# Kernel tuning notes

Hardware: AMD Instinct MI355X
Metric: run time of the kernel (lower is better)

Reference implementation:

```python
"""One inference step of a hybrid streaming encoder trunk (DEPTH layers), run for two request groups that share the same weights.

Layer: x += W_o( g_A * P_A(HGRN2(h)) + g_B * P_B(FoX(h)) ), h = RMSNorm(x); then x += W2 relu(W1 RMSNorm(x))^2.
All token-mixer inputs and both branch gates come from ONE combined input projection of h.
Both mixers are per-frame causal, which is stricter than the chunk-causal requirement.
The HGRN2 recurrence runs in blocks of CHUNK frames, and each frame still reads only state from frames at or before itself.
Forgetting attention is swept in 128-query blocks over the prompt.

Inputs:
  x_prompt        (BATCH, SEQ, D_MODEL)       first SEQ frames of BATCH new streams (positions 0..SEQ-1)
  x_sample        (DEC_BATCH, DEC_SEQ, D_MODEL) next frames of DEC_BATCH running streams (positions PAST_LEN..)
  cache_fox_k     (DEPTH, DEC_BATCH, PAST_LEN, H_B, DH_B)  cached FoX keys
  cache_fox_v     (DEPTH, DEC_BATCH, PAST_LEN, H_B, DH_B)  cached FoX values
  cache_fox_logf  (DEPTH, DEC_BATCH, PAST_LEN, H_B)        cached per-row, per-head log forget values
  state_hgrn      (DEPTH, DEC_BATCH, H_A, DK_A, DV_A)      HGRN2 recurrent state
  weights (see setup_inputs)

Returns the tuple
  (y_prompt   (BATCH, SEQ, D_MODEL),
   y_sample   (DEC_BATCH, DEC_SEQ, D_MODEL),
   new_k_p    (DEPTH, BATCH, SEQ, H_B, DH_B),
   new_v_p    (DEPTH, BATCH, SEQ, H_B, DH_B),
   new_lf_p   (DEPTH, BATCH, SEQ, H_B),
   new_S_p    (DEPTH, BATCH, H_A, DK_A, DV_A),
   new_k_s    (DEPTH, DEC_BATCH, DEC_SEQ, H_B, DH_B),
   new_v_s    (DEPTH, DEC_BATCH, DEC_SEQ, H_B, DH_B),
   new_lf_s   (DEPTH, DEC_BATCH, DEC_SEQ, H_B),
   new_S_s    (DEPTH, DEC_BATCH, H_A, DK_A, DV_A))
"""
import jax, jax.numpy as jnp
from jax import lax
import numpy as np

D_MODEL = 2048
BATCH = 2
SEQ = 4096
DEPTH = 1
DEC_BATCH = 32
DEC_SEQ = 32
PAST_LEN = 4096

CHUNK = 64
Q_BLOCK = 128
H_A = 8
DK_A = 128
DV_A = 128
W_A = H_A * DK_A
WV_A = H_A * DV_A
H_B = 8
DH_B = 128
W_B = H_B * DH_B
D_FF = 4 * D_MODEL
N_BRANCH = 2
EPS = 1e-6
FOX_FORGET_BIAS = 2.0
IN_SIZES = (W_A, W_A, WV_A, WV_A, W_B, W_B, W_B, H_B, N_BRANCH * D_MODEL)
N_IN = W_A * 2 + WV_A * 2 + W_B * 3 + H_B + N_BRANCH * D_MODEL


def _in_splits():
    return [int(v) for v in np.cumsum(IN_SIZES)[:-1]]


def rmsnorm(x, g):
    xf = x.astype(jnp.float32)
    y = xf * lax.rsqrt(jnp.mean(xf * xf, axis=-1, keepdims=True) + EPS)
    return (y * g.astype(jnp.float32)).astype(x.dtype)


def _gla_block(S, blk):
    q, k, v, lf = blk
    C = q.shape[1]
    b = jnp.cumsum(lf, axis=1)
    causal = jnp.tril(jnp.ones((C, C), dtype=bool))
    diff = b[:, :, None] - b[:, None, :]
    decay = jnp.exp(jnp.where(causal[None, :, :, None, None], diff, -jnp.inf))
    attn = jnp.einsum('bthd,bshd,btshd->bths', q, k, decay)
    o = (jnp.einsum('bthd,bhde->bthe', q * jnp.exp(b), S)
         + jnp.einsum('bths,bshe->bthe', attn, v))
    b_end = b[:, -1]
    S_new = (jnp.exp(b_end)[..., None] * S
             + jnp.einsum('bshd,bshe->bhde', k * jnp.exp(b_end[:, None] - b), v))
    return S_new, o


def hgrn2_mix(S0, q, k, v, lf):
    B, L = q.shape[0], q.shape[1]
    if L <= CHUNK:
        return _gla_block(S0, (q, k, v, lf))
    n = L // CHUNK
    def blocks(a):
        return jnp.moveaxis(a.reshape((B, n, CHUNK) + a.shape[2:]), 1, 0)
    S_new, o = lax.scan(_gla_block, S0, (blocks(q), blocks(k), blocks(v), blocks(lf)))
    o = jnp.moveaxis(o, 0, 1).reshape((B, L) + o.shape[3:])
    return S_new, o


def fox_attend(q, cq, qpos, k, v, ck, kpos):
    s = jnp.einsum('bthd,bshd->bhts', q, k).astype(jnp.float32) * (DH_B ** -0.5)
    s = s + jnp.moveaxis(cq, 2, 1)[..., None] - jnp.moveaxis(ck, 2, 1)[:, :, None, :]
    mask = kpos[None, :] <= qpos[:, None]
    p = jax.nn.softmax(jnp.where(mask[None, None], s, -jnp.inf), axis=-1)
    return jnp.einsum('bhts,bshd->bthd', p.astype(v.dtype), v)


def fox_prompt(q, k, v, lf):
    B, L = q.shape[0], q.shape[1]
    c = jnp.cumsum(lf, axis=1)
    pos = jnp.arange(L)
    nb = L // Q_BLOCK
    qb = jnp.moveaxis(q.reshape(B, nb, Q_BLOCK, H_B, DH_B), 1, 0)
    cb = jnp.moveaxis(c.reshape(B, nb, Q_BLOCK, H_B), 1, 0)
    pb = pos.reshape(nb, Q_BLOCK)
    o = lax.map(lambda a: fox_attend(a[0], a[1], a[2], k, v, c, pos), (qb, cb, pb))
    return jnp.moveaxis(o, 0, 1).reshape(B, L, H_B, DH_B)


def fox_sample(q, k, v, lf, ck, cv, clf):
    P = ck.shape[1]
    T = q.shape[1]
    k_all = jnp.concatenate([ck, k], axis=1)
    v_all = jnp.concatenate([cv, v], axis=1)
    c_all = jnp.cumsum(jnp.concatenate([clf.astype(jnp.float32), lf], axis=1), axis=1)
    kpos = jnp.arange(P + T)
    return fox_attend(q, c_all[:, P:], P + jnp.arange(T), k_all, v_all, c_all, kpos)


def _layer(x, S0, past, norm1, w_in, b_fox_f, lb, gnorm_a, w_pa, w_pb, w_o, norm2, w1, w2):
    B, L, _ = x.shape
    h = rmsnorm(x, norm1)
    proj = h @ w_in
    a_q, a_f, a_i, a_g, b_q, b_k, b_v, b_fl, gate = jnp.split(proj, _in_splits(), axis=-1)
    fa = lb + (1.0 - lb) * jax.nn.sigmoid(a_f.astype(jnp.float32))
    lf_a = jnp.log(fa).reshape(B, L, H_A, DK_A)
    qa = jax.nn.silu(a_q).reshape(B, L, H_A, DK_A)
    ka = (1.0 - fa).reshape(B, L, H_A, DK_A)
    va = a_i.reshape(B, L, H_A, DV_A)
    S_new, oa = hgrn2_mix(S0, qa, ka, va, lf_a)
    oa = rmsnorm(oa, gnorm_a) * jax.nn.silu(a_g.astype(jnp.float32)).reshape(B, L, H_A, DV_A)
    oa = oa.reshape(B, L, WV_A).astype(x.dtype)
    qb = b_q.reshape(B, L, H_B, DH_B)
    kb = b_k.reshape(B, L, H_B, DH_B)
    vb = b_v.reshape(B, L, H_B, DH_B)
    lf_b = jax.nn.log_sigmoid(b_fl.astype(jnp.float32) + b_fox_f.astype(jnp.float32))
    if past is None:
        ob = fox_prompt(qb, kb, vb, lf_b)
    else:
        ob = fox_sample(qb, kb, vb, lf_b, past[0], past[1], past[2])
    ob = ob.reshape(B, L, W_B).astype(x.dtype)
    g = jax.nn.sigmoid(gate.astype(jnp.float32)).astype(x.dtype)
    g_a, g_b = jnp.split(g, 2, axis=-1)
    merged = g_a * (oa @ w_pa) + g_b * (ob @ w_pb)
    x = x + merged @ w_o
    u = jnp.square(jax.nn.relu(rmsnorm(x, norm2) @ w1))
    x = x + u @ w2
    return x, S_new, kb, vb, lf_b


def setup_inputs(seed: int = 0) -> dict:
    key = jax.random.key(seed)
    ks = jax.random.split(key, 20)
    f32 = jnp.float32
    def nrm(k, shape, scale):
        return jax.random.normal(k, shape, f32) * scale
    return {
        'x_prompt': nrm(ks[0], (BATCH, SEQ, D_MODEL), 1.0),
        'x_sample': nrm(ks[1], (DEC_BATCH, DEC_SEQ, D_MODEL), 1.0),
        'cache_fox_k': nrm(ks[2], (DEPTH, DEC_BATCH, PAST_LEN, H_B, DH_B), 1.0),
        'cache_fox_v': nrm(ks[3], (DEPTH, DEC_BATCH, PAST_LEN, H_B, DH_B), 1.0),
        'cache_fox_logf': jax.nn.log_sigmoid(nrm(ks[4], (DEPTH, DEC_BATCH, PAST_LEN, H_B), 1.0) + FOX_FORGET_BIAS),
        'state_hgrn': nrm(ks[5], (DEPTH, DEC_BATCH, H_A, DK_A, DV_A), 0.5),
        'norm1': 1.0 + nrm(ks[6], (DEPTH, D_MODEL), 0.01),
        'w_in': nrm(ks[7], (DEPTH, D_MODEL, N_IN), D_MODEL ** -0.5),
        'b_fox_f': FOX_FORGET_BIAS + nrm(ks[8], (DEPTH, H_B), 0.1),
        'lb_logits': nrm(ks[9], (DEPTH + 1, W_A), 0.1),
        'gnorm_a': 1.0 + nrm(ks[10], (DEPTH, DV_A), 0.01),
        'w_pa': nrm(ks[11], (DEPTH, WV_A, D_MODEL), WV_A ** -0.5),
        'w_pb': nrm(ks[12], (DEPTH, W_B, D_MODEL), W_B ** -0.5),
        'w_o': nrm(ks[13], (DEPTH, D_MODEL, D_MODEL), D_MODEL ** -0.5),
        'norm2': 1.0 + nrm(ks[14], (DEPTH, D_MODEL), 0.01),
        'w1': nrm(ks[15], (DEPTH, D_MODEL, D_FF), D_MODEL ** -0.5),
        'w2': nrm(ks[16], (DEPTH, D_FF, D_MODEL), D_FF ** -0.5),
        'norm_f': 1.0 + nrm(ks[17], (D_MODEL,), 0.01),
    }


def reference(x_prompt, x_sample, cache_fox_k, cache_fox_v, cache_fox_logf, state_hgrn,
              norm1, w_in, b_fox_f, lb_logits, gnorm_a, w_pa, w_pb, w_o, norm2, w1, w2, norm_f):
    lower = jnp.cumsum(jax.nn.softmax(lb_logits.astype(jnp.float32), axis=0), axis=0)
    xp, xs = x_prompt, x_sample
    kp_l, vp_l, lfp_l, Sp_l, ks_l, vs_l, lfs_l, Ss_l = [], [], [], [], [], [], [], []
    for l in range(DEPTH):
        wts = (norm1[l], w_in[l], b_fox_f[l], lower[l], gnorm_a[l], w_pa[l], w_pb[l],
               w_o[l], norm2[l], w1[l], w2[l])
        S0 = jnp.zeros((xp.shape[0], H_A, DK_A, DV_A), jnp.float32)
        xp, Sp, kp, vp, lfp = _layer(xp, S0, None, *wts)
        xs, Ss, ks, vs, lfs = _layer(xs, state_hgrn[l],
                                     (cache_fox_k[l], cache_fox_v[l], cache_fox_logf[l]), *wts)
        kp_l.append(kp); vp_l.append(vp); lfp_l.append(lfp); Sp_l.append(Sp)
        ks_l.append(ks); vs_l.append(vs); lfs_l.append(lfs); Ss_l.append(Ss)
    y_prompt = rmsnorm(xp, norm_f)
    y_sample = rmsnorm(xs, norm_f)
    return (y_prompt, y_sample,
            jnp.stack(kp_l), jnp.stack(vp_l), jnp.stack(lfp_l), jnp.stack(Sp_l),
            jnp.stack(ks_l), jnp.stack(vs_l), jnp.stack(lfs_l), jnp.stack(Ss_l))
```

## Files before the change

### kernel.hip

```cpp
#include <hip/hip_runtime.h>
#include <cstdio>
#include <cstdint>

constexpr int D_MODEL = 2048, SEQ = 4096, NB_P = 2, NB_S = 32, T_S = 32, PAST = 4096;
constexpr int MP = NB_P * SEQ;
constexpr int MS = NB_S * T_S;
constexpr int MROWS = MP + MS;
constexpr int NH = 8, DH = 128, W1K = 1024;
constexpr int D_FF = 8192;
constexpr int N_IN = 11272;
constexpr int N_INP = 11264;
constexpr int COL_FL = 7168;
constexpr int CHK = 32;
constexpr int NCH = SEQ / CHK;
constexpr int NU_P = NB_P * NH * NCH;
constexpr int NU_S = NB_S * NH;
constexpr int NU = NU_P + NU_S;
constexpr int SKV_S = PAST + T_S;
constexpr float EPS = 1e-6f;
constexpr float LOG2E = 1.4426950408889634f;
constexpr float QSCALE = 0.08838834764831845f * LOG2E;

#define GAS __attribute__((address_space(1)))
#define LAS __attribute__((address_space(3)))
#define DI __device__ __forceinline__
typedef unsigned short bf16;
typedef unsigned char uchar;
typedef short bf16x8 __attribute__((ext_vector_type(8)));
typedef short s16x4 __attribute__((ext_vector_type(4)));
typedef float f32x2 __attribute__((ext_vector_type(2)));
typedef float f32x4 __attribute__((ext_vector_type(4)));
typedef float f32x16 __attribute__((ext_vector_type(16)));
typedef unsigned u32x2 __attribute__((ext_vector_type(2)));
typedef unsigned u32x4 __attribute__((ext_vector_type(4)));
typedef __bf16 nbf2 __attribute__((ext_vector_type(2)));

DI unsigned pk2(float lo, float hi) { f32x2 x = {lo, hi}; nbf2 y = __builtin_convertvector(x, nbf2); return __builtin_bit_cast(unsigned, y); }
DI float bf_lo(unsigned u) { return __uint_as_float(u << 16); }
DI float bf_hi(unsigned u) { return __uint_as_float(u & 0xffff0000u); }
DI float fexp2(float x) { return __builtin_amdgcn_exp2f(x); }
DI float fexp(float x) { return __builtin_amdgcn_exp2f(x * LOG2E); }
DI float frcp(float x) { return __builtin_amdgcn_rcpf(x); }
DI float flog(float x) { return __builtin_amdgcn_logf(x) * 0.6931471805599453f; }
DI float fsigmoid(float x) { return frcp(1.0f + fexp(-x)); }
DI float fsilu(float x) { return x * fsigmoid(x); }
DI float wave_sum(float v) {
#pragma unroll
    for (int o = 1; o < 64; o <<= 1) v += __shfl_xor(v, o);
    return v;
}
#define MFMA32(a, b, c) __builtin_amdgcn_mfma_f32_32x32x16_bf16((a), (b), (c), 0, 0, 0)

DI unsigned off_a(unsigned row, unsigned ch) { return 2048u * (row >> 3) + 512u * (ch >> 2) + 64u * (row & 7u) + 16u * ((ch & 3u) ^ ((row >> 2) & 3u)); }
struct FragAddr { unsigned row_e, row_o, trn0, trn1, trp0, trp1; };
DI FragAddr make_frag_addr(int lane) {
    FragAddr a; const unsigned r = lane & 31, h = lane >> 5, blk = (lane >> 4) & 1, q = (lane & 15) >> 2, p = lane & 3;
    a.row_e = off_a(r, h); a.row_o = off_a(r, 2 + h);
    const unsigned ch = 2 * blk + (p >> 1);
    a.trn0 = off_a(8 * h + q, ch) + 8 * (p & 1); a.trn1 = off_a(8 * h + q + 4, ch) + 8 * (p & 1);
    a.trp0 = off_a(4 * h + q, ch) + 8 * (p & 1); a.trp1 = off_a(4 * h + q + 8, ch) + 8 * (p & 1);
    return a;
}
DI bf16x8 frag_row(LAS uchar* img, const FragAddr& fa, int R0, int s) { return *(LAS bf16x8*)(img + ((s & 1) ? fa.row_o : fa.row_e) + 256 * R0 + 512 * (s >> 1)); }
template <bool PERM> DI bf16x8 frag_tr(LAS uchar* img, const FragAddr& fa, int K0, int c, int ks) {
    const int imm = 256 * K0 + 4096 * ks + 512 * c;
    const s16x4 lo = __builtin_amdgcn_ds_read_tr16_b64_v4i16((LAS s16x4*)(img + (PERM ? fa.trp0 : fa.trn0) + imm));
    const s16x4 hi = __builtin_amdgcn_ds_read_tr16_b64_v4i16((LAS s16x4*)(img + (PERM ? fa.trp1 : fa.trn1) + imm));
    return (bf16x8){lo[0], lo[1], lo[2], lo[3], hi[0], hi[1], hi[2], hi[3]};
}
DI bf16x8 pack_acc(const f32x16& x, int s) {
    u32x4 p;
    p[0] = pk2(x[8 * s + 0], x[8 * s + 1]); p[1] = pk2(x[8 * s + 2], x[8 * s + 3]); p[2] = pk2(x[8 * s + 4], x[8 * s + 5]); p[3] = pk2(x[8 * s + 6], x[8 * s + 7]);
    return __builtin_bit_cast(bf16x8, p);
}

constexpr size_t MiB = 1u << 20;
constexpr size_t WS_CTL = 0, CTL_ZERO_BYTES = 1 * MiB;
constexpr size_t WS_WIN = 2 * MiB;
constexpr size_t WS_WPA = 46 * MiB, WS_WPB = 50 * MiB;
constexpr size_t WS_WO = 54 * MiB;
constexpr size_t WS_W1 = 62 * MiB;
constexpr size_t WS_W2 = 94 * MiB;
constexpr size_t WS_H = 126 * MiB;
constexpr size_t WS_QA = 162 * MiB, WS_VA = 180 * MiB, WS_GA = 198 * MiB, WS_QB = 216 * MiB, WS_KB = 234 * MiB, WS_VB = 252 * MiB;
constexpr size_t WS_LFA = 270 * MiB;
constexpr size_t WS_G = 306 * MiB;
constexpr size_t WS_LFB = 378 * MiB;
constexpr size_t WS_LB = 379 * MiB;
constexpr size_t WS_C2P = 380 * MiB;
constexpr size_t WS_C2S = 381 * MiB;
constexpr size_t WS_DEC = 386 * MiB;
constexpr size_t WS_DS = 388 * MiB;
constexpr size_t WS_SP = 532 * MiB;
constexpr size_t WS_OA = 596 * MiB, WS_OB = 614 * MiB;
constexpr size_t WS_T1 = 632 * MiB;
constexpr size_t WS_MG = 704 * MiB;
constexpr size_t WS_X1 = 740 * MiB;
constexpr size_t WS_U = 812 * MiB;
constexpr size_t WS_END = 956 * MiB;
constexpr int CW_BAR = 4096;
constexpr size_t OUT_Y = 0, OUT_KP = (size_t)MROWS * 2048, OUT_VP = OUT_KP + (size_t)MP * 1024, OUT_LFP = OUT_VP + (size_t)MP * 1024, OUT_SP = OUT_LFP + (size_t)MP * 8,
                 OUT_KS = OUT_SP + (size_t)NB_P * NH * 128 * 128, OUT_VS = OUT_KS + (size_t)MS * 1024, OUT_LFS = OUT_VS + (size_t)MS * 1024, OUT_SS = OUT_LFS + (size_t)MS * 8,
                 OUT_END = OUT_SS + (size_t)NB_S * NH * 128 * 128;
constexpr int NWAVES = 8;
constexpr int RING_OFF = 0, RING_BYTES = 131072;
constexpr int LDSCTL_OFF = RING_BYTES, MISC_OFF = LDSCTL_OFF + 320;
constexpr int SCR_OFF = RING_BYTES + 1024;
constexpr int QIMG_OFF = SCR_OFF + 8192;
constexpr int LDS_BYTES = 163840;

#define RLX_AGENT __ATOMIC_RELAXED, __HIP_MEMORY_SCOPE_AGENT
namespace pg8 {
#define PG8_LAS __attribute__((address_space(3)))
typedef unsigned short bf16_t;
typedef short bf16x8 __attribute__((ext_vector_type(8)));
typedef float f32x4 __attribute__((ext_vector_type(4)));
typedef unsigned u32x4 __attribute__((ext_vector_type(4)));
constexpr int BM = 256, BK = 64, HALF = 128, HTB = HALF * BK * 2  , STAGE_BYTES = 8 * HTB, NXCD = 8, WGM = 8;

__host__ __device__ __forceinline__ int lds_byte(int r, int c) { const int st = (r >> 4) * 2 + (c >> 5), rr = r & 15, cc = c & 31, ob = rr * 64 + cc * 2; return st * 1024 + (ob ^ (((ob >> 9) & 1) << 5)); }
__host__ __device__ __forceinline__ void stage_rc(int b, int& R, int& C) { const int st = b / 1024, sb = b % 1024, swz = sb ^ (((sb >> 9) & 1) << 5); R = (st >> 1) * 16 + swz / 64; C = (st & 1) * 32 + (swz % 64) / 2; }
__host__ __device__ __forceinline__ int perm32(int rho) { const int n = rho >> 4, i = rho & 15; return 8 * (i >> 2) + 4 * n + (i & 3); }

struct Unit { int pm, pn, k0, nt, ks; };
struct Gemm { const bf16_t* A; const bf16_t* Bt; int M, N, K; };

struct StaticOrder {
    int nM, nN, nwg, G, c;
    __host__ __device__ __forceinline__ void init(int M, int N, int G_, int c_) { nM = M / BM; nN = N / BM; nwg = nM * nN; G = G_; c = c_; }
    __host__ __device__ __forceinline__ void map(int wgid, int& pm, int& pn) const {
        { const int q = nwg / NXCD, r = nwg % NXCD, xcd = wgid % NXCD, off = wgid / NXCD; wgid = (xcd < r ? xcd * (q + 1) : r * (q + 1) + (xcd - r) * q) + off; }
        const int nig = WGM * nN, gid = wgid / nig, fm = gid * WGM, gsz = (nM - fm) < WGM ? (nM - fm) : WGM;
        pm = fm + ((wgid % nig) % gsz); pn = (wgid % nig) / gsz;
    }
    __host__ __device__ __forceinline__ bool next(int i, Unit& u) const {
        const long L = (long)i * G + c; if (L >= nwg) return false;
        int pm, pn; map((int)L, pm, pn);
        u = Unit{pm, pn, 0, 0, -1}; return true;
    }
    __device__ __forceinline__ void a_ready(const Unit&) const {}
    __device__ __forceinline__ void done(const Unit&) const {}
};


template <class Epi, class Sched, bool ALIGN_EPI = false, bool SP2 = false>
__device__ __forceinline__ void gemm_phase(PG8_LAS unsigned char* lds, const Gemm g, const Sched& S, const Epi& E) {
    const int tid = threadIdx.x, wid = __builtin_amdgcn_readfirstlane(tid >> 6), lane = tid & 63, wr = wid >> 2, wc = wid & 3, fr = lane & 15, fq = lane >> 4;
    const int K = g.K;
    unsigned voffA[2], voffB[2];
#pragma unroll
    for (int i = 0; i < 2; ++i) { int R, C; stage_rc(tid * 16 + i * 8192, R, C); const int Rb = Epi::PERM ? ((R & ~31) + perm32(R & 31)) : R;
        voffA[i] = (unsigned)(R * K + C) * 2u; voffB[i] = (unsigned)(Rb * K + C) * 2u; }
    const size_t kstep = (size_t)(BK * 2);
    const size_t hstep = (size_t)HALF * K * 2;
    const size_t tstep = 2 * hstep;
    const unsigned ldsw = (unsigned)wid * 1024u;
    const int aoff = lds_byte(wr * 64 + fr, fq * 8), boff = lds_byte(wc * 32 + fr, fq * 8);
#define PG8_SA(b, h) (((b) * 2 + (h)) * HTB)
#define PG8_SB(b, h) ((4 + (b) * 2 + (h)) * HTB)
#define PG8_STAGE(bufoff, gbase, voff) do { _Pragma("unroll") for (int _i = 0; _i < 2; ++_i) \
        __builtin_amdgcn_global_load_lds((const unsigned*)((const char*)(gbase) + (voff)[_i]), (PG8_LAS unsigned*)(lds + (bufoff) + ldsw + _i * 8192), 16, 0, 0); } while (0)
#define PG8_LDA(dst, b, h) do { _Pragma("unroll") for (int m = 0; m < 4; ++m) _Pragma("unroll") for (int k = 0; k < 2; ++k) dst[m][k] = *(const PG8_LAS bf16x8*)(lds + PG8_SA(b, h) + aoff + m * 2048 + k * 1024); } while (0)
#define PG8_LDB(dst, b, h) do { _Pragma("unroll") for (int n = 0; n < 2; ++n) _Pragma("unroll") for (int k = 0; k < 2; ++k) dst[n][k] = *(const PG8_LAS bf16x8*)(lds + PG8_SB(b, h) + boff + n * 2048 + k * 1024); } while (0)
#define PG8_MMA(ai, bj, At, Bt) do { __builtin_amdgcn_s_setprio(1); _Pragma("unroll") for (int m = 0; m < 4; ++m) _Pragma("unroll") for (int n = 0; n < 2; ++n) _Pragma("unroll") for (int k = 0; k < 2; ++k) \
        acc[ai][bj][m][n] = __builtin_amdgcn_mfma_f32_16x16x32_bf16(Bt[n][k], At[m][k], acc[ai][bj][m][n], 0, 0, 0); __builtin_amdgcn_s_setprio(0); } while (0)
#define PG8_WAIT_V(n) asm volatile("s_waitcnt vmcnt(" #n ")" ::: "memory")
#define PG8_WAIT_L(n) asm volatile("s_waitcnt lgkmcnt(" #n ")" ::: "memory")
#define PG8_BAR __builtin_amdgcn_s_barrier()
#define PG8_SCHED __builtin_amdgcn_sched_barrier(0)
    Unit cur, nxt; int ui = 0;
    if (!S.next(0, cur)) return;
    f32x4 acc[2][2][4][2];
#pragma unroll
    for (int a = 0; a < 2; ++a)
#pragma unroll
        for (int b = 0; b < 2; ++b)
#pragma unroll
            for (int m = 0; m < 4; ++m)
#pragma unroll
                for (int n = 0; n < 2; ++n) acc[a][b][m][n] = (f32x4){0.f, 0.f, 0.f, 0.f};
    bf16x8 At[4][2], B0[2][2], B1[2][2];
    const char* cA = (const char*)g.A + (size_t)cur.pm * tstep + (size_t)cur.k0 * kstep; const char* cB = (const char*)g.Bt + (size_t)cur.pn * tstep + (size_t)cur.k0 * kstep;
    S.a_ready(cur);
    if constexpr (SP2) {
        PG8_STAGE(PG8_SB(0, 0), cB, voffB); PG8_STAGE(PG8_SB(0, 1), cB + hstep, voffB); PG8_STAGE(PG8_SA(0, 0), cA, voffA); PG8_STAGE(PG8_SA(0, 1), cA + hstep, voffA);
        if (wr == 1) PG8_BAR;
        PG8_WAIT_V(2); PG8_BAR;
        PG8_STAGE(PG8_SB(1, 0), cB + kstep, voffB); PG8_STAGE(PG8_SA(1, 0), cA + kstep, voffA); PG8_STAGE(PG8_SB(1, 1), cB + hstep + kstep, voffB);
        PG8_WAIT_V(6); PG8_BAR;
    } else {
        PG8_STAGE(PG8_SB(0, 0), cB, voffB); PG8_STAGE(PG8_SA(0, 0), cA, voffA); PG8_STAGE(PG8_SB(0, 1), cB + hstep, voffB); PG8_STAGE(PG8_SA(0, 1), cA + hstep, voffA);
        if (wr == 1) PG8_BAR;
        PG8_WAIT_V(4); PG8_BAR;
        PG8_STAGE(PG8_SB(1, 0), cB + kstep, voffB); PG8_STAGE(PG8_SA(1, 0), cA + kstep, voffA); PG8_STAGE(PG8_SB(1, 1), cB + hstep + kstep, voffB);
        PG8_WAIT_V(6); PG8_BAR;
    }
    for (;;) {
        const bool has_next = S.next(ui + 1, nxt);
        const char* nA = has_next ? (const char*)g.A + (size_t)nxt.pm * tstep + (size_t)nxt.k0 * kstep : cA; const char* nB = has_next ? (const char*)g.Bt + (size_t)nxt.pn * tstep + (size_t)nxt.k0 * kstep : cB;
        const int nt = cur.nt ? cur.nt : K / BK;
        for (int t = 0; t < nt; t += 2) {
            if constexpr (Epi::MID) { if (t == E.tmid(cur)) E.mid(acc, cur, wr, wc, fr, fq); }
            const bool last = (t == nt - 2);
            const char* a1 = cA + (size_t)(t + 1) * kstep;
            const char* a2 = last ? nA : cA + (size_t)(t + 2) * kstep; const char* b2 = last ? nB : cB + (size_t)(t + 2) * kstep;
            const char* a3 = a2 + kstep; const char* b3 = b2 + kstep;
            if (last && has_next) S.a_ready(nxt);
            if constexpr (SP2) {
            PG8_LDB(B0, 0, 0); PG8_LDB(B1, 0, 1); PG8_SCHED; PG8_LDA(At, 0, 0); PG8_STAGE(PG8_SA(1, 1), a1 + hstep, voffA);
            PG8_WAIT_V(8); PG8_WAIT_L(0); PG8_BAR; PG8_MMA(0, 0, At, B0); PG8_MMA(0, 1, At, B1); PG8_BAR; PG8_SCHED;
            PG8_LDA(At, 0, 1); PG8_STAGE(PG8_SB(0, 0), b2, voffB); PG8_STAGE(PG8_SB(0, 1), b2 + hstep, voffB); PG8_STAGE(PG8_SA(0, 0), a2, voffA);
            PG8_WAIT_V(8); PG8_WAIT_L(0); PG8_BAR; PG8_MMA(1, 0, At, B0); PG8_MMA(1, 1, At, B1); PG8_BAR; PG8_SCHED;
            PG8_LDB(B0, 1, 0); PG8_LDB(B1, 1, 1); PG8_SCHED; PG8_LDA(At, 1, 0); PG8_STAGE(PG8_SA(0, 1), a2 + hstep, voffA);
            PG8_WAIT_V(8); PG8_WAIT_L(0); PG8_BAR; PG8_MMA(0, 0, At, B0); PG8_MMA(0, 1, At, B1); PG8_BAR; PG8_SCHED;
            PG8_LDA(At, 1, 1); PG8_STAGE(PG8_SB(1, 0), b3, voffB); PG8_STAGE(PG8_SB(1, 1), b3 + hstep, voffB); PG8_STAGE(PG8_SA(1, 0), a3, voffA);
            PG8_WAIT_V(8); PG8_WAIT_L(0); PG8_BAR; PG8_MMA(1, 0, At, B0); PG8_MMA(1, 1, At, B1); PG8_BAR; PG8_SCHED;
            } else {
            PG8_LDB(B0, 0, 0); PG8_SCHED; PG8_LDA(At, 0, 0); PG8_STAGE(PG8_SA(1, 1), a1 + hstep, voffA);
            PG8_WAIT_L(8); PG8_BAR; PG8_WAIT_L(0); PG8_MMA(0, 0, At, B0); PG8_BAR; PG8_SCHED;
            PG8_LDB(B1, 0, 1); PG8_STAGE(PG8_SB(0, 0), b2, voffB);
            PG8_BAR; PG8_WAIT_L(0); PG8_MMA(0, 1, At, B1); PG8_BAR;
            PG8_LDA(At, 0, 1); PG8_STAGE(PG8_SA(0, 0), a2, voffA);
            PG8_BAR; PG8_WAIT_L(0); PG8_MMA(1, 0, At, B0); PG8_BAR; PG8_SCHED;
            PG8_STAGE(PG8_SB(0, 1), b2 + hstep, voffB);
            PG8_WAIT_V(6); PG8_BAR; PG8_MMA(1, 1, At, B1); PG8_BAR;
            PG8_LDB(B0, 1, 0); PG8_SCHED; PG8_LDA(At, 1, 0); PG8_STAGE(PG8_SA(0, 1), a2 + hstep, voffA);
            PG8_WAIT_L(8); PG8_BAR; PG8_WAIT_L(0); PG8_MMA(0, 0, At, B0); PG8_BAR; PG8_SCHED;
            PG8_LDB(B1, 1, 1); PG8_STAGE(PG8_SB(1, 0), b3, voffB);
            PG8_BAR; PG8_WAIT_L(0); PG8_MMA(0, 1, At, B1); PG8_BAR;
            PG8_LDA(At, 1, 1); PG8_STAGE(PG8_SA(1, 0), a3, voffA);
            PG8_BAR; PG8_WAIT_L(0); PG8_MMA(1, 0, At, B0); PG8_BAR; PG8_SCHED;
            PG8_STAGE(PG8_SB(1, 1), b3 + hstep, voffB);
            PG8_WAIT_V(6); PG8_BAR; PG8_MMA(1, 1, At, B1); PG8_BAR;
            }
        }
        if constexpr (ALIGN_EPI) { if (wr == 0) PG8_BAR; }
        if constexpr (!Epi::AFTER_DRAIN) { E(acc, cur, wr, wc, fr, fq); S.done(cur); }
        if (!has_next) break;
#pragma unroll
        for (int a = 0; a < 2; ++a)
#pragma unroll
            for (int b = 0; b < 2; ++b)
#pragma unroll
                for (int m = 0; m < 4; ++m)
#pragma unroll
                    for (int n = 0; n < 2; ++n) acc[a][b][m][n] = (f32x4){0.f, 0.f, 0.f, 0.f};
        cur = nxt; cA = nA; cB = nB; ++ui;
        if constexpr (ALIGN_EPI) { if (wr == 1) PG8_BAR; }
    }
    PG8_WAIT_V(0);
    if constexpr (!ALIGN_EPI) { if (wr == 0) PG8_BAR; }
    PG8_BAR;
    if constexpr (Epi::AFTER_DRAIN) { E.fused(acc, cur, wr, wc, fr, fq, lds, wid, lane); S.done(cur); }
#undef PG8_SA
#undef PG8_SB
#undef PG8_STAGE
#undef PG8_LDA
#undef PG8_LDB
#undef PG8_MMA
#undef PG8_WAIT_V
#undef PG8_WAIT_L
#undef PG8_BAR
#undef PG8_SCHED
}
}

namespace pg8 {
DI void unpack8(const u32x4 w, float (&f)[8]) { f[0] = bf_lo(w[0]); f[1] = bf_hi(w[0]); f[2] = bf_lo(w[1]); f[3] = bf_hi(w[1]); f[4] = bf_lo(w[2]); f[5] = bf_hi(w[2]); f[6] = bf_lo(w[3]); f[7] = bf_hi(w[3]); }

struct EpiInProj {
    static constexpr bool PERM = true, AFTER_DRAIN = false, MID = false;
    uchar* ws; float* out;
    DI void operator()(const f32x4 (&acc)[2][2][4][2], const Unit& u0, int wr, int wc, int fr, int fq) const {
        Unit u = u0; asm volatile("" : "+s"(u.pm), "+s"(u.pn));
        { int ln; asm volatile("v_mbcnt_lo_u32_b32 %0, -1, 0\n\tv_mbcnt_hi_u32_b32 %0, -1, %0" : "=v"(ln)); fr = ln & 15; fq = ln >> 4; }
        const int grp = u.pn < 28 ? (u.pn >> 2) : 7;
        const int ld = (grp == 7) ? 4096 : 1024;
        const int cg0 = ((grp == 7) ? (u.pn - 28) : (u.pn & 3)) * BM + wc * 32 + 8 * fq;
        const size_t oboff = grp == 0 ? WS_QA : grp == 1 ? WS_LFA : grp == 2 ? WS_VA : grp == 3 ? WS_GA : grp == 4 ? WS_QB : grp == 5 ? WS_KB : grp == 6 ? WS_VB : WS_G;
        uchar* ob = ws + oboff;
        float* of = out + ((grp == 5) ? ((u.pm < 32) ? OUT_KP : OUT_KS - (size_t)MP * 1024) : ((u.pm < 32) ? OUT_VP : OUT_VS - (size_t)MP * 1024));
        float lb[2][8];
#pragma unroll
        for (int bj = 0; bj < 2; ++bj)
#pragma unroll
            for (int e = 0; e < 8; ++e) lb[bj][e] = 0.f;
        if (grp == 1) { const float* LB = (const float*)(ws + WS_LB);
#pragma unroll
            for (int bj = 0; bj < 2; ++bj) { const f32x4 a = *(const f32x4*)(LB + cg0 + bj * HALF), b = *(const f32x4*)(LB + cg0 + bj * HALF + 4);
                lb[bj][0] = a[0]; lb[bj][1] = a[1]; lb[bj][2] = a[2]; lb[bj][3] = a[3]; lb[bj][4] = b[0]; lb[bj][5] = b[1]; lb[bj][6] = b[2]; lb[bj][7] = b[3]; }
        }
#pragma unroll
        for (int ai = 0; ai < 2; ++ai)
#pragma unroll
            for (int m = 0; m < 4; ++m) {
                const size_t roff = (size_t)(u.pm * BM + wr * 64 + fr + ai * HALF + m * 16) * ld + cg0;
#pragma unroll
                for (int bj = 0; bj < 2; ++bj) {
                    float v[8];
#pragma unroll
                    for (int e = 0; e < 4; ++e) { v[e] = acc[ai][bj][m][0][e]; v[4 + e] = acc[ai][bj][m][1][e]; }
                    if (grp == 5 || grp == 6) { *(f32x4*)(of + roff + bj * HALF) = acc[ai][bj][m][0]; *(f32x4*)(of + roff + bj * HALF + 4) = acc[ai][bj][m][1]; }
                    if (grp == 0 || grp == 3) {
#pragma unroll
                        for (int e = 0; e < 8; ++e) v[e] = fsilu(v[e]);
                    } else if (grp == 1) {
#pragma unroll
                        for (int e = 0; e < 8; ++e) { const float s = fsigmoid(v[e]); v[e] = flog(lb[bj][e] + (1.0f - lb[bj][e]) * s); }
                    } else if (grp == 4) {
#pragma unroll
                        for (int e = 0; e < 8; ++e) v[e] *= QSCALE;
                    } else if (grp == 7) {
#pragma unroll
                        for (int e = 0; e < 8; ++e) v[e] = fsigmoid(v[e]);
                    }
                    if (grp == 1) { float* p = (float*)ob + roff + bj * HALF; *(f32x4*)p = (f32x4){v[0], v[1], v[2], v[3]}; *(f32x4*)(p + 4) = (f32x4){v[4], v[5], v[6], v[7]}; }
                    else { u32x4 w; w[0] = pk2(v[0], v[1]); w[1] = pk2(v[2], v[3]); w[2] = pk2(v[4], v[5]); w[3] = pk2(v[6], v[7]); *(u32x4*)((bf16*)ob + roff + bj * HALF) = w; }
                }
            }
    }
};

template <int MODE> struct EpiMix {
    static constexpr bool PERM = true, AFTER_DRAIN = false, MID = false;
    const bf16* G; float* T1; bf16* O; int ld;
    DI void operator()(const f32x4 (&acc)[2][2][4][2], const Unit& u, int wr, int wc, int fr, int fq) const {
        const int row0 = u.pm * BM + wr * 64 + fr, col0 = u.pn * BM + wc * 32 + 8 * fq;
#pragma unroll
        for (int ai = 0; ai < 2; ++ai)
#pragma unroll
            for (int m = 0; m < 4; ++m) {
                const int r = row0 + ai * HALF + m * 16;
#pragma unroll
                for (int bj = 0; bj < 2; ++bj) {
                    const int c = col0 + bj * HALF;
                    float v[8];
#pragma unroll
                    for (int e = 0; e < 4; ++e) { v[e] = acc[ai][bj][m][0][e]; v[4 + e] = acc[ai][bj][m][1][e]; }
                    if (MODE == 0) {
                        float g[8]; unpack8(*(const u32x4*)(G + (size_t)r * 4096 + c), g);
                        float* t = T1 + (size_t)r * 2048 + c;
                        *(f32x4*)t = (f32x4){v[0] * g[0], v[1] * g[1], v[2] * g[2], v[3] * g[3]}; *(f32x4*)(t + 4) = (f32x4){v[4] * g[4], v[5] * g[5], v[6] * g[6], v[7] * g[7]};
                    } else if (MODE == 1) {
                        float g[8]; unpack8(*(const u32x4*)(G + (size_t)r * 4096 + 2048 + c), g);
                        const float* t = T1 + (size_t)r * 2048 + c; const f32x4 t0 = *(const f32x4*)t, t1 = *(const f32x4*)(t + 4);
                        u32x4 w; w[0] = pk2(t0[0] + v[0] * g[0], t0[1] + v[1] * g[1]); w[1] = pk2(t0[2] + v[2] * g[2], t0[3] + v[3] * g[3]);
                        w[2] = pk2(t1[0] + v[4] * g[4], t1[1] + v[5] * g[5]); w[3] = pk2(t1[2] + v[6] * g[6], t1[3] + v[7] * g[7]);
                        *(u32x4*)(O + (size_t)r * 2048 + c) = w;
                    } else {
#pragma unroll
                        for (int e = 0; e < 8; ++e) { const float t = fmaxf(v[e], 0.f); v[e] = t * t; }
                        u32x4 w; w[0] = pk2(v[0], v[1]); w[1] = pk2(v[2], v[3]); w[2] = pk2(v[4], v[5]); w[3] = pk2(v[6], v[7]);
                        *(u32x4*)(O + (size_t)r * ld + c) = w;
                    }
                }
            }
    }
};

struct SplitOrder {
    StaticOrder full; int nN, KT, KS;
    __device__ __forceinline__ void init(int N, int K, int G, int c, int KS_) { full.init(MP, N, G, c); nN = N / BM; KT = K / BK; KS = KS_; }
    __device__ __forceinline__ bool next(int i, Unit& u) const {
        const int L = i * full.G + full.c, nsp = (MS / BM) * nN * KS;
        if (L >= full.nwg + nsp) return false;
        const bool isfull = L < full.nwg;
        int pmf, pnf; full.map(isfull ? L : 0, pmf, pnf);
        const int s = isfull ? 0 : L - full.nwg, ks = s % KS, tile = s / KS, ntk = KT / KS;
        u = Unit{isfull ? pmf : MP / BM + tile / nN, isfull ? pnf : tile % nN, isfull ? 0 : ks * ntk, isfull ? 0 : ntk, isfull ? -1 : ks};
        return true;
    }
    __device__ __forceinline__ void a_ready(const Unit&) const {}
    __device__ __forceinline__ void done(const Unit&) const {}
};
struct EpiResid {
    static constexpr bool PERM = false, AFTER_DRAIN = false, MID = false;
    const float* base; float* out; float* slab;
    DI void operator()(const f32x4 (&acc)[2][2][4][2], const Unit& u, int wr, int wc, int fr, int fq) const {
        const int row0 = u.pm * BM + wr * 64 + fr, col0 = u.pn * BM + wc * 32 + 4 * fq;
        if (u.ks < 0) {
#pragma unroll
            for (int ai = 0; ai < 2; ++ai)
#pragma unroll
                for (int m = 0; m < 4; ++m) { const size_t off = (size_t)(row0 + ai * HALF + m * 16) * 2048 + col0;
#pragma unroll
                    for (int bj = 0; bj < 2; ++bj)
#pragma unroll
                        for (int n = 0; n < 2; ++n) { const f32x4 b = *(const f32x4*)(base + off + bj * HALF + n * 16); *(f32x4*)(out + off + bj * HALF + n * 16) = b + acc[ai][bj][m][n]; } }
        } else {
            float* sl = slab + (size_t)u.ks * ((size_t)MS * 2048) - (size_t)MP * 2048;
#pragma unroll
            for (int ai = 0; ai < 2; ++ai)
#pragma unroll
                for (int m = 0; m < 4; ++m) { const size_t off = (size_t)(row0 + ai * HALF + m * 16) * 2048 + col0;
#pragma unroll
                    for (int bj = 0; bj < 2; ++bj)
#pragma unroll
                        for (int n = 0; n < 2; ++n) *(f32x4*)(sl + off + bj * HALF + n * 16) = acc[ai][bj][m][n]; }
        }
    }
};
}
#define XB_TMO      128
#define XB_XCNT(j)  (256  + 64 * (j))
#define XB_XSUB(j)  (1280 + 64 * (j))
#define XB_XGEN(j)  (2304 + 64 * (j))
#define XB_TOP      3328
#define XB_TOPGEN   3392
#define XCD_BAR_WORDS 3456
#define XB_SPIN_CAP (1u << 18)

__device__ __forceinline__ unsigned xb_ld(unsigned* p)              { return __hip_atomic_load(p, __ATOMIC_RELAXED, __HIP_MEMORY_SCOPE_AGENT); }
__device__ __forceinline__ unsigned xb_add(unsigned* p, unsigned v) { return __hip_atomic_fetch_add(p, v, __ATOMIC_RELAXED, __HIP_MEMORY_SCOPE_AGENT); }
__device__ __forceinline__ unsigned xb_xcc_id() { return (unsigned)__builtin_amdgcn_s_getreg((3 << 11) | 20) & 0xFu; }
#define XB_SPIN(cond, bar) do { unsigned _sp = 0; while (cond) { __builtin_amdgcn_s_sleep(1); \
    if ((++_sp & 255u) == 0u) { if (xb_ld(&(bar)[XB_TMO])) break; if (_sp > XB_SPIN_CAP) { atomicAdd(&(bar)[XB_TMO], 1u); break; } } } } while (0)

struct XcdBarrier {
    unsigned* bar; unsigned x;
    volatile LAS unsigned* st;
};

__device__ __forceinline__ XcdBarrier xcd_barrier_post(unsigned* bar, volatile LAS unsigned* st) {
    XcdBarrier b; b.bar = bar; b.x = xb_xcc_id(); b.st = st;
    if (threadIdx.x == 0) (void)xb_add(&bar[XB_XCNT(b.x)], 1u);
    return b;
}
__device__ __forceinline__ void xcd_barrier_complete(unsigned* bar, unsigned x, unsigned& nloc, unsigned& nx) {
    const unsigned G = gridDim.x * gridDim.y * gridDim.z;
    unsigned sum, cnt, mine, sp = 0u;
    for (;;) {
        sum = 0u; cnt = 0u; mine = 0u;
#pragma unroll
        for (unsigned j = 0; j < 16; ++j) { const unsigned c = xb_ld(&bar[XB_XCNT(j)]); sum += c; cnt += (c > 0u) ? 1u : 0u; mine = (j == x) ? c : mine; }
        if (sum == G) break;
        __builtin_amdgcn_s_sleep(1);
        if ((++sp & 255u) == 0u) { if (xb_ld(&bar[XB_TMO])) break; if (sp > XB_SPIN_CAP) { atomicAdd(&bar[XB_TMO], 1u); break; } }
    }
    nloc = mine > 0u ? mine : 1u; nx = cnt > 0u ? cnt : 1u;
}

__device__ __forceinline__ void xcd_barrier(const XcdBarrier& b) {
    asm volatile("s_waitcnt vmcnt(0)" ::: "memory");
    __syncthreads();
    if (threadIdx.x == 0) {
        unsigned* bar = b.bar;
        __builtin_amdgcn_s_waitcnt(0);
        unsigned nloc = b.st[0], nx = b.st[1];
        if (nloc == 0u) { xcd_barrier_complete(bar, b.x, nloc, nx); b.st[0] = nloc; b.st[1] = nx; }
        const unsigned old = xb_add(&bar[XB_XSUB(b.x)], 1u);
        const unsigned gen = old / nloc;
        if (old + 1u == (gen + 1u) * nloc) {
            __builtin_amdgcn_fence(__ATOMIC_RELEASE, "agent");
            asm volatile("s_waitcnt vmcnt(0)" ::: "memory");
            const unsigned og = xb_add(&bar[XB_TOP], 1u);
            const unsigned tg = og / nx;
            if (og + 1u == (tg + 1u) * nx) xb_add(&bar[XB_TOPGEN], 1u);
            else XB_SPIN(xb_ld(&bar[XB_TOPGEN]) == tg, bar);
            __builtin_amdgcn_fence(__ATOMIC_ACQUIRE, "agent");
            xb_add(&bar[XB_XGEN(b.x)], 1u);
            asm volatile("s_waitcnt vmcnt(0)" ::: "memory");
        } else {
            XB_SPIN(xb_ld(&bar[XB_XGEN(b.x)]) == gen, bar);
            __builtin_amdgcn_fence(__ATOMIC_ACQUIRE, "agent");
            asm volatile("s_waitcnt vmcnt(0)" ::: "memory");
        }
    }
    __syncthreads();
}


struct Frame {
    LAS uchar* lds;
    int tid, lane, wave, G, bid;
    const float *x_p, *x_s, *ck, *cv, *clf, *st0, *norm1, *w_in, *b_fox, *lb_logits, *gnorm, *w_pa, *w_pb, *w_o, *norm2, *w1, *w2, *norm_f;
    float* out; uchar* ws;
};
template <class T> DI T* wsp(const Frame& F, size_t off) { return (T*)(F.ws + off); }
DI const float* xrow(const Frame& F, int row) { return row < MP ? F.x_p + (size_t)row * D_MODEL : F.x_s + (size_t)(row - MP) * D_MODEL; }

DI void p0_transpose_item(const float* W, int ldw, int K, bf16* WT, int nblk, int shift_from, int shift, LAS uchar* img, const FragAddr& fa, int item, int lane) {
    const int kb = item / nblk, nb = item % nblk, k0 = 64 * kb, n0 = 64 * nb, n0s = n0 + (n0 >= shift_from ? shift : 0);
    const float* src = W + (size_t)(k0 + (lane >> 4)) * ldw + n0s + 4 * (lane & 15);
    f32x4 r[16];
#pragma unroll
    for (int i = 0; i < 16; ++i) r[i] = *(const f32x4*)(src + (size_t)(4 * i) * ldw);
#pragma unroll
    for (int i = 0; i < 16; ++i) *(LAS u32x2*)(img + off_a((unsigned)(4 * i + (lane >> 4)), (unsigned)((lane & 15) >> 1)) + 8 * (lane & 1)) = (u32x2){pk2(r[i][0], r[i][1]), pk2(r[i][2], r[i][3])};
    bf16* dst = WT + (size_t)(n0 + (lane & 31)) * K + k0 + 8 * (lane >> 5);
#pragma unroll
    for (int c = 0; c < 2; ++c)
#pragma unroll
        for (int ks = 0; ks < 4; ++ks) { const bf16x8 v = frag_tr<false>(img, fa, 0, c, ks); *(bf16x8*)(dst + (size_t)(32 * c) * K + 16 * ks) = v; }
}
template <bool WITH_FL> DI void rms_row_bf16(const Frame& F, const float* xr, const float* g, bf16* orow, int row) {
    const f32x4* xv = (const f32x4*)xr + F.lane; const f32x4* gv = (const f32x4*)g + F.lane;
    f32x4 v[8]; float s = 0.f;
#pragma unroll
    for (int j = 0; j < 8; ++j) { v[j] = xv[64 * j]; s += (v[j][0] * v[j][0] + v[j][1] * v[j][1]) + (v[j][2] * v[j][2] + v[j][3] * v[j][3]); }
    const float rstd = 1.0f / sqrtf(wave_sum(s) * (1.0f / D_MODEL) + EPS);
    u32x2* o8 = (u32x2*)orow + F.lane;
#pragma unroll
    for (int j = 0; j < 8; ++j) { v[j] = v[j] * rstd * gv[64 * j]; o8[64 * j] = (u32x2){pk2(v[j][0], v[j][1]), pk2(v[j][2], v[j][3])}; }
    if (WITH_FL) {
        float mine = 0.f;
#pragma unroll
        for (int c = 0; c < 8; ++c) {
            float a = 0.f;
#pragma unroll
            for (int j = 0; j < 8; ++j) { const f32x4 w = *((const LAS f32x4*)(F.lds + RING_OFF) + c * 512 + 64 * j + F.lane); a += (v[j][0] * w[0] + v[j][1] * w[1]) + (v[j][2] * w[2] + v[j][3] * w[3]); }
            const float t = wave_sum(a); if (F.lane == c) mine = t;
            asm volatile("" ::: "memory");
        }
        if (F.lane < 8) {
            const float z = mine + F.b_fox[F.lane];
            const float ls = fminf(z, 0.f) - log1pf(expf(-fabsf(z)));
            wsp<float>(F, WS_LFB)[(size_t)row * 8 + F.lane] = ls;
            if (row < MP) F.out[OUT_LFP + (size_t)row * 8 + F.lane] = ls; else F.out[OUT_LFS + (size_t)(row - MP) * 8 + F.lane] = ls;
        }
    }
}
DI void p0_prologue(const Frame& F) {
    LAS uchar* img = F.lds + RING_OFF + F.wave * 16384;
    const FragAddr fa = make_frag_addr(F.lane);
    const int gw = F.bid * NWAVES + F.wave, NGW = F.G * NWAVES;
    { const int gid = F.bid * 512 + F.tid; if (gid < W1K) { const float a = F.lb_logits[gid], b = F.lb_logits[W1K + gid]; wsp<float>(F, WS_LB)[gid] = 1.0f / (1.0f + expf(b - a)); } }
    for (int idx = F.tid; idx < D_MODEL * 2; idx += NWAVES * 64) { const int k = idx >> 1, hf = idx & 1; const f32x4 w = *(const f32x4*)(F.w_in + (size_t)k * N_IN + COL_FL + 4 * hf);
        LAS float* t = (LAS float*)(F.lds + RING_OFF) + (4 * hf) * D_MODEL + k; t[0] = w[0]; t[D_MODEL] = w[1]; t[2 * D_MODEL] = w[2]; t[3 * D_MODEL] = w[3]; }
    __syncthreads();
    for (int m = gw; m < MROWS; m += NGW) rms_row_bf16<true>(F, xrow(F, m), F.norm1, wsp<bf16>(F, WS_H) + (size_t)m * D_MODEL, m);
    __syncthreads();
    constexpr int I_IN = (D_MODEL / 64) * (N_INP / 64), I_PA = (W1K / 64) * (D_MODEL / 64), I_O = (D_MODEL / 64) * (D_MODEL / 64), I_1 = (D_MODEL / 64) * (D_FF / 64), I_2 = (D_FF / 64) * (D_MODEL / 64);
    constexpr int NITEMS = I_IN + 2 * I_PA + I_O + I_1 + I_2;
    for (int it = gw; it < NITEMS; it += NGW) {
        int r = it;
        if (r < I_IN) { p0_transpose_item(F.w_in, N_IN, D_MODEL, wsp<bf16>(F, WS_WIN), N_INP / 64, COL_FL, 8, img, fa, r, F.lane); continue; } r -= I_IN;
        if (r < I_PA) { p0_transpose_item(F.w_pa, D_MODEL, W1K, wsp<bf16>(F, WS_WPA), D_MODEL / 64, 1 << 30, 0, img, fa, r, F.lane); continue; } r -= I_PA;
        if (r < I_PA) { p0_transpose_item(F.w_pb, D_MODEL, W1K, wsp<bf16>(F, WS_WPB), D_MODEL / 64, 1 << 30, 0, img, fa, r, F.lane); continue; } r -= I_PA;
        if (r < I_O) { p0_transpose_item(F.w_o, D_MODEL, D_MODEL, wsp<bf16>(F, WS_WO), D_MODEL / 64, 1 << 30, 0, img, fa, r, F.lane); continue; } r -= I_O;
        if (r < I_1) { p0_transpose_item(F.w1, D_FF, D_MODEL, wsp<bf16>(F, WS_W1), D_FF / 64, 1 << 30, 0, img, fa, r, F.lane); continue; } r -= I_1;
        p0_transpose_item(F.w2, D_MODEL, D_FF, wsp<bf16>(F, WS_W2), D_MODEL / 64, 1 << 30, 0, img, fa, r, F.lane);
    }
}

DI void scan_rows(const float* src, int n, float (&carry)[8], float* dst, size_t dstride, int j0, int lane) {
    for (int i0 = 0; i0 < n; i0 += 64) {
        const int j = i0 + lane; const bool ok = j < n;
        float v[8];
        { f32x4 a = {0.f, 0.f, 0.f, 0.f}, b = {0.f, 0.f, 0.f, 0.f}; if (ok) { a = *(const f32x4*)(src + (size_t)j * 8); b = *(const f32x4*)(src + (size_t)j * 8 + 4); }
          v[0] = a[0]; v[1] = a[1]; v[2] = a[2]; v[3] = a[3]; v[4] = b[0]; v[5] = b[1]; v[6] = b[2]; v[7] = b[3]; }
#pragma unroll
        for (int h = 0; h < 8; ++h) {
#pragma unroll
            for (int o = 1; o < 64; o <<= 1) { const float t = __shfl_up(v[h], o); if (lane >= o) v[h] += t; }
            v[h] += carry[h];
            carry[h] = __shfl(v[h], 63);
            if (ok) dst[(size_t)h * dstride + j0 + j] = v[h] * LOG2E;
        }
    }
}
DI void sum_rows(const float* src, int n, float (&tot)[8], int lane) {
    float a[8];
#pragma unroll
    for (int h = 0; h < 8; ++h) a[h] = 0.f;
#pragma unroll 1
    for (int j0 = 0; j0 < n; j0 += 512) {
        f32x4 x[8], y[8];
#pragma unroll
        for (int i = 0; i < 8; ++i) { const float* p = src + (size_t)(j0 + 64 * i + lane) * 8; x[i] = *(const f32x4*)p; y[i] = *(const f32x4*)(p + 4); }
#pragma unroll
        for (int i = 0; i < 8; ++i) { a[0] += x[i][0]; a[1] += x[i][1]; a[2] += x[i][2]; a[3] += x[i][3]; a[4] += y[i][0]; a[5] += y[i][1]; a[6] += y[i][2]; a[7] += y[i][3]; }
    }
#pragma unroll
    for (int h = 0; h < 8; ++h) tot[h] = wave_sum(a[h]);
}
DI void p2_scans(const Frame& F) {
    const int gw = F.bid * NWAVES + F.wave;
    if (gw >= (NB_P + NB_S) * 8) return;
    const int sq = gw >> 3, seg = gw & 7;
    float carry[8];
    const float* lfb = wsp<float>(F, WS_LFB);
    if (sq < NB_P) { const float* src = lfb + (size_t)sq * SEQ * 8;
        sum_rows(src, seg * 512, carry, F.lane);
        scan_rows(src + (size_t)seg * 512 * 8, 512, carry, wsp<float>(F, WS_C2P) + (size_t)sq * 8 * SEQ, SEQ, seg * 512, F.lane); }
    else { const int b = sq - NB_P; float* dst = wsp<float>(F, WS_C2S) + (size_t)b * 8 * SKV_S; const float* src = F.clf + (size_t)b * PAST * 8;
        sum_rows(src, seg * 512, carry, F.lane);
        scan_rows(src + (size_t)seg * 512 * 8, 512, carry, dst, SKV_S, seg * 512, F.lane);
        if (seg == 7) scan_rows(lfb + (size_t)(MP + b * T_S) * 8, T_S, carry, dst, SKV_S, PAST, F.lane); }
}

DI void unit_rc(int u, int& row0, int& head) { if (u < NU_P) { const int bh = u >> 7, c = u & 127; row0 = (bh >> 3) * SEQ + c * CHK; head = bh & 7; } else { const int su = u - NU_P; row0 = MP + (su >> 3) * T_S; head = su & 7; } }
constexpr int HG_QT = 0, HG_KT = 8192, HG_KP = 16384, HG_V = 24576, HG_SP = 32768;
template <bool WRITE_DEC> DI void hgrn_prep(const Frame& F, int u, int tl, LAS uchar* base) {
    int row0, head; unit_rc(u, row0, head);
    if (tl < 128) {
        const int d = tl;
        const float* lfp = wsp<float>(F, WS_LFA) + (size_t)row0 * W1K + head * DH + d; const bf16* qp = wsp<bf16>(F, WS_QA) + (size_t)row0 * W1K + head * DH + d;
        float lf[CHK], bb[CHK], q[CHK];
#pragma unroll
        for (int t = 0; t < CHK; ++t) { lf[t] = lfp[(size_t)t * W1K]; q[t] = __uint_as_float((unsigned)qp[(size_t)t * W1K] << 16); }
        float b = 0.f;
#pragma unroll
        for (int t = 0; t < CHK; ++t) { b += lf[t]; bb[t] = b; }
        const float bend = b;
#pragma unroll
        for (int t = 0; t < CHK; ++t) {
            const float k = 1.0f - fexp(lf[t]);
            const float qt = q[t] * fexp(bb[t]), kt = k * fexp(-bb[t]), kp = k * fexp(bend - bb[t]);
            const unsigned a = off_a((unsigned)t, (unsigned)(d >> 3)) + (unsigned)(d & 7) * 2u;
            *(LAS unsigned short*)(base + HG_QT + a) = (unsigned short)(pk2(qt, 0.f) & 0xffffu);
            *(LAS unsigned short*)(base + HG_KT + a) = (unsigned short)(pk2(kt, 0.f) & 0xffffu);
            *(LAS unsigned short*)(base + HG_KP + a) = (unsigned short)(pk2(kp, 0.f) & 0xffffu);
        }
        if (WRITE_DEC) wsp<float>(F, WS_DEC)[(size_t)u * DH + d] = fexp(bend);
    } else {
        const int t2 = tl - 128; const bf16* vp = wsp<bf16>(F, WS_VA) + (size_t)row0 * W1K + head * DH;
#pragma unroll
        for (int i = 0; i < 4; ++i) { const int idx = t2 + 128 * i, row = idx >> 4, ch = idx & 15;
            *(LAS u32x4*)(base + HG_V + off_a((unsigned)row, (unsigned)ch)) = *(const u32x4*)(vp + (size_t)row * W1K + ch * 8); }
    }
}
DI void p3_hgrn_local(const Frame& F) {
    const int hw = F.wave >> 2, wl = F.wave & 3, tl = F.tid & 255, lane = F.lane, h = lane >> 5;
    LAS uchar* base = F.lds + RING_OFF + hw * 65536;
    const FragAddr fa = make_frag_addr(lane);
    for (int it = F.bid; it < NU / 2; it += F.G) {
        const int u = 2 * it + hw;
        hgrn_prep<true>(F, u, tl, base);
        __syncthreads();
        float* ds = wsp<float>(F, WS_DS) + (size_t)u * (DH * DH);
        const int dt = wl;
        const bf16x8 a0 = frag_tr<false>(base + HG_KP, fa, 0, dt, 0), a1 = frag_tr<false>(base + HG_KP, fa, 0, dt, 1);
#pragma unroll
        for (int et = 0; et < 4; ++et) {
            f32x16 acc;
#pragma unroll
            for (int i = 0; i < 16; ++i) acc[i] = 0.f;
            acc = MFMA32(a0, frag_tr<false>(base + HG_V, fa, 0, et, 0), acc);
            acc = MFMA32(a1, frag_tr<false>(base + HG_V, fa, 0, et, 1), acc);
#pragma unroll
            for (int i = 0; i < 16; ++i) { const int d = 32 * dt + (i & 3) + 8 * (i >> 2) + 4 * h; ds[(size_t)d * DH + 32 * et + (lane & 31)] = acc[i]; }
        }
        __syncthreads();
    }
}
DI void p4_hgrn_scan(const Frame& F) {
    const int gid = F.bid * 512 + F.tid, NT = F.G * 512;
    const float* DSb = wsp<float>(F, WS_DS); const float* DEC = wsp<float>(F, WS_DEC); bf16* SP = wsp<bf16>(F, WS_SP);
    for (int ch = gid; ch < NB_P * NH * DH * (DH / 2); ch += NT) {
        const int bh = ch >> 13, d = (ch >> 6) & 127, e = (ch & 63) * 2;
        float s0 = 0.f, s1 = 0.f;
        const size_t eo = (size_t)d * DH + e;
#pragma unroll 1
        for (int c0 = 0; c0 < NCH; c0 += 16) {
            f32x2 dv[16]; float dc[16];
#pragma unroll
            for (int j = 0; j < 16; ++j) { const int u = bh * NCH + c0 + j; dv[j] = *(const f32x2*)(DSb + (size_t)u * (DH * DH) + eo); dc[j] = DEC[(size_t)u * DH + d]; }
#pragma unroll
            for (int j = 0; j < 16; ++j) { const int u = bh * NCH + c0 + j;
                *(unsigned*)(SP + (size_t)u * (DH * DH) + eo) = pk2(s0, s1);
                s0 = s0 * dc[j] + dv[j][0]; s1 = s1 * dc[j] + dv[j][1]; }
        }
        *(f32x2*)(F.out + OUT_SP + (size_t)bh * (DH * DH) + eo) = (f32x2){s0, s1};
    }
    for (int i = gid; i < NU_S * DH * DH / 4; i += NT) {
        const int su = i >> 12, r = i & 4095, d = r >> 5;
        const int u = NU_P + su;
        const f32x4 s0 = *(const f32x4*)(F.st0 + (size_t)i * 4), dv = *(const f32x4*)(DSb + (size_t)u * (DH * DH) + (size_t)r * 4); const float dc = DEC[(size_t)u * DH + d];
        *(f32x4*)(F.out + OUT_SS + (size_t)i * 4) = s0 * dc + dv;
    }
}
DI void p5_hgrn_out(const Frame& F) {
    const int hw = F.wave >> 2, wl = F.wave & 3, tl = F.tid & 255, lane = F.lane, h = lane >> 5, t = lane & 31;
    LAS uchar* base = F.lds + RING_OFF + hw * 65536;
    LAS float* red = (LAS float*)(F.lds + SCR_OFF) + hw * 128;
    const FragAddr fa = make_frag_addr(lane);
    for (int it = F.bid; it < NU / 2; it += F.G) {
        const int u = 2 * it + hw;
        int row0, head; unit_rc(u, row0, head);
        hgrn_prep<false>(F, u, tl, base);
        if (u < NU_P) {
            const bf16* sp = wsp<bf16>(F, WS_SP) + (size_t)u * (DH * DH);
#pragma unroll
            for (int i = 0; i < 8; ++i) { const int idx = tl + 256 * i, row = idx >> 4, ch = idx & 15;
                *(LAS u32x4*)(base + HG_SP + off_a((unsigned)row, (unsigned)ch)) = *(const u32x4*)(sp + (size_t)row * DH + ch * 8); }
        } else {
            const float* sp = F.st0 + (size_t)(u - NU_P) * (DH * DH);
#pragma unroll
            for (int i = 0; i < 16; ++i) { const int idx = tl + 256 * i, row = idx >> 5, c4 = idx & 31; const f32x4 v = *(const f32x4*)(sp + (size_t)row * DH + c4 * 4);
                *(LAS u32x2*)(base + HG_SP + off_a((unsigned)row, (unsigned)(c4 >> 1)) + 8 * (c4 & 1)) = (u32x2){pk2(v[0], v[1]), pk2(v[2], v[3])}; }
        }
        __syncthreads();
        const int et = wl;
        bf16x8 qf[8];
#pragma unroll
        for (int ks = 0; ks < 8; ++ks) qf[ks] = frag_row(base + HG_QT, fa, 0, ks);
        f32x16 at, o;
#pragma unroll
        for (int i = 0; i < 16; ++i) { at[i] = 0.f; o[i] = 0.f; }
#pragma unroll
        for (int ks = 0; ks < 8; ++ks) at = MFMA32(frag_row(base + HG_KT, fa, 0, ks), qf[ks], at);
#pragma unroll
        for (int i = 0; i < 16; ++i) { const int s = (i & 3) + 8 * (i >> 2) + 4 * h; at[i] = (s <= t) ? at[i] : 0.f; }
#pragma unroll
        for (int ks = 0; ks < 8; ++ks) o = MFMA32(frag_tr<false>(base + HG_SP, fa, 0, et, ks), qf[ks], o);
        o = MFMA32(frag_tr<true>(base + HG_V, fa, 0, et, 0), pack_acc(at, 0), o);
        o = MFMA32(frag_tr<true>(base + HG_V, fa, 0, et, 1), pack_acc(at, 1), o);
        float ss = 0.f;
#pragma unroll
        for (int i = 0; i < 16; ++i) ss += o[i] * o[i];
        ss += __shfl_xor(ss, 32);
        if (h == 0) red[wl * 32 + t] = ss;
        __syncthreads();
        const float tot = (red[t] + red[32 + t]) + (red[64 + t] + red[96 + t]);
        const float rstd = 1.0f / sqrtf(tot * (1.0f / DH) + EPS);
        const bf16* ga = wsp<bf16>(F, WS_GA) + (size_t)(row0 + t) * W1K + head * DH; bf16* oa = wsp<bf16>(F, WS_OA) + (size_t)(row0 + t) * W1K + head * DH;
#pragma unroll
        for (int g = 0; g < 4; ++g) {
            const int e0 = 32 * et + 8 * g + 4 * h;
            const f32x4 gn = *(const f32x4*)(F.gnorm + e0); const u32x2 gw2 = *(const u32x2*)(ga + e0);
            const float v0 = o[4 * g + 0] * rstd * gn[0] * bf_lo(gw2[0]), v1 = o[4 * g + 1] * rstd * gn[1] * bf_hi(gw2[0]), v2 = o[4 * g + 2] * rstd * gn[2] * bf_lo(gw2[1]), v3 = o[4 * g + 3] * rstd * gn[3] * bf_hi(gw2[1]);
            *(u32x2*)(oa + e0) = (u32x2){pk2(v0, v1), pk2(v2, v3)};
        }
        __syncthreads();
    }
}

template <bool QLDS> DI bool flash_qk(const bool MASK, const bf16x8 (&qf)[8], LAS uchar* qimg, LAS uchar* kimg, int R0, const f32x4 (&ckv)[4], float cq2, int kabs0, int qabs, float& m, float& l, f32x16 (&o)[4], bf16x8& pf0, bf16x8& pf1, int lane, const FragAddr& fa) {
    const int h = lane >> 5;
    f32x16 s;
#pragma unroll
    for (int i = 0; i < 16; ++i) s[i] = 0.f;
#pragma unroll
    for (int ks = 0; ks < 8; ++ks) s = MFMA32(frag_row(kimg, fa, R0, ks), QLDS ? frag_row(qimg, fa, 0, ks) : qf[ks], s);
    float mx = -INFINITY;
#pragma unroll
    for (int g = 0; g < 4; ++g) {
        const f32x4 ck = ckv[g];
#pragma unroll
        for (int e = 0; e < 4; ++e) {
            float v = s[4 * g + e] + (cq2 - ck[e]);
            if (MASK) { const int key = kabs0 + 8 * g + 4 * h + e; v = (key <= qabs) ? v : -INFINITY; }
            s[4 * g + e] = v; mx = fmaxf(mx, v);
        }
    }
    mx = fmaxf(mx, __shfl_xor(mx, 32));
    if (__all(mx < m - 150.f)) return false;
    if (__any(mx > m)) {
        const float mn = fmaxf(m, mx), alpha = fexp2(m - mn);
        m = mn; l *= alpha;
#pragma unroll
        for (int dt = 0; dt < 4; ++dt) o[dt] = o[dt] * alpha;
    }
    float ps = 0.f;
#pragma unroll
    for (int i = 0; i < 16; ++i) { const float p = fexp2(s[i] - m); s[i] = p; ps += p; }
    l += ps;
    pf0 = pack_acc(s, 0); pf1 = pack_acc(s, 1);
    return true;
}
DI void flash_pv(LAS uchar* vimg, int R0, const bf16x8& pf0, const bf16x8& pf1, f32x16 (&o)[4], const FragAddr& fa) {
#pragma unroll
    for (int dt = 0; dt < 4; ++dt) o[dt] = MFMA32(frag_tr<true>(vimg, fa, R0, dt, 0), pf0, o[dt]);
#pragma unroll
    for (int dt = 0; dt < 4; ++dt) o[dt] = MFMA32(frag_tr<true>(vimg, fa, R0, dt, 1), pf1, o[dt]);
}

DI void attn_prompt_unit(const Frame& F, int bh, int qb) {
    const int lane = F.lane, w = F.wave, wq = w & 3, wk = w >> 2, h = lane >> 5, c = lane & 31, tid = F.tid;
    const int b = bh >> 3, head = bh & 7;
    const FragAddr fa = make_frag_addr(lane);
    const bf16* Qg = wsp<bf16>(F, WS_QB) + (size_t)b * SEQ * W1K + head * DH;
    const bf16* Kg = wsp<bf16>(F, WS_KB) + (size_t)b * SEQ * W1K + head * DH;
    const bf16* Vg = wsp<bf16>(F, WS_VB) + (size_t)b * SEQ * W1K + head * DH;
    const float* c2 = wsp<float>(F, WS_C2P) + (size_t)bh * SEQ;
    const int q0 = qb * 128, qabs = q0 + 32 * wq + c, nit = qb + 1;
    bf16x8 qf[8];
#pragma unroll
    for (int ks = 0; ks < 8; ++ks) qf[ks] = *(const bf16x8*)(Qg + (size_t)qabs * W1K + 16 * ks + 8 * h);
    const float cq2 = c2[qabs];
    float m = -1e30f, l = 0.f; f32x16 o[4];
#pragma unroll
    for (int dt = 0; dt < 4; ++dt)
#pragma unroll
        for (int i = 0; i < 16; ++i) o[dt][i] = 0.f;
    u32x4 kr[4], vr[4]; f32x4 cr = {0.f, 0.f, 0.f, 0.f};
#define AP_LOAD(itx) do { _Pragma("unroll") for (int i = 0; i < 4; ++i) { const int idx = tid + 512 * i, key = idx >> 4, ch = idx & 15; const size_t go = (size_t)((itx) * 128 + key) * W1K + ch * 8; \
        kr[i] = *(const u32x4*)(Kg + go); vr[i] = *(const u32x4*)(Vg + go); } if (tid < 32) cr = *(const f32x4*)(c2 + (itx) * 128 + tid * 4); } while (0)
#define AP_WRITE(sx) do { LAS uchar* sb_ = F.lds + RING_OFF + (sx) * 65536; _Pragma("unroll") for (int i = 0; i < 4; ++i) { const int idx = tid + 512 * i, key = idx >> 4, ch = idx & 15; \
        const unsigned a = (unsigned)(key >> 6) * 16384u + off_a((unsigned)(key & 63), (unsigned)ch); *(LAS u32x4*)(sb_ + a) = kr[i]; *(LAS u32x4*)(sb_ + 32768 + a) = vr[i]; } if (tid < 32) *((LAS f32x4*)(F.lds + SCR_OFF + 1024) + (sx) * 32 + tid) = cr; } while (0)
    AP_LOAD(nit - 1); AP_WRITE((nit - 1) & 1);
    __syncthreads();
    for (int it = nit - 1; it >= 0; --it) {
        const bool more = it > 0;
        if (more) AP_LOAD(it - 1);
        LAS uchar* sb = F.lds + RING_OFF + (it & 1) * 65536;
        LAS uchar* kimg = sb + wk * 16384; LAS uchar* vimg = sb + 32768 + wk * 16384;
        const int kabs0 = it * 128 + wk * 64;
        bf16x8 pf0, pf1;
        const bool diag = (it == nit - 1);
#pragma unroll 1
        for (int R0 = 32; R0 >= 0; R0 -= 32) {
            f32x4 ckv[4];
            { const LAS float* cl = (const LAS float*)(F.lds + SCR_OFF + 1024) + (it & 1) * 128 + wk * 64 + R0 + 4 * h;
#pragma unroll
              for (int g = 0; g < 4; ++g) ckv[g] = *(const LAS f32x4*)(cl + 8 * g); }
            if (flash_qk<false>(diag, qf, nullptr, kimg, R0, ckv, cq2, kabs0 + R0, qabs, m, l, o, pf0, pf1, lane, fa)) flash_pv(vimg, R0, pf0, pf1, o, fa);
        }
        if (more) AP_WRITE((it - 1) & 1);
        __syncthreads();
    }
#undef AP_LOAD
#undef AP_WRITE
    LAS f32x4* xb = (LAS f32x4*)(F.lds + RING_OFF) + wq * (17 * 64);
    if (wk == 1) {
#pragma unroll
        for (int dt = 0; dt < 4; ++dt)
#pragma unroll
            for (int g = 0; g < 4; ++g) xb[(dt * 4 + g) * 64 + lane] = (f32x4){o[dt][4 * g], o[dt][4 * g + 1], o[dt][4 * g + 2], o[dt][4 * g + 3]};
        xb[16 * 64 + lane] = (f32x4){m, l, 0.f, 0.f};
    }
    __syncthreads();
    if (wk == 0) {
        const f32x4 ml = xb[16 * 64 + lane];
        const float mn = fmaxf(m, ml[0]), a0 = fexp2(m - mn), a1 = fexp2(ml[0] - mn);
        float lt = l * a0 + ml[1] * a1;
        lt += __shfl_xor(lt, 32);
        const float inv = 1.0f / lt;
        bf16* og = wsp<bf16>(F, WS_OB) + (size_t)(b * SEQ + qabs) * W1K + head * DH;
#pragma unroll
        for (int dt = 0; dt < 4; ++dt)
#pragma unroll
            for (int g = 0; g < 4; ++g) {
                const f32x4 p = xb[(dt * 4 + g) * 64 + lane];
                const float v0 = (o[dt][4 * g] * a0 + p[0] * a1) * inv, v1 = (o[dt][4 * g + 1] * a0 + p[1] * a1) * inv, v2 = (o[dt][4 * g + 2] * a0 + p[2] * a1) * inv, v3 = (o[dt][4 * g + 3] * a0 + p[3] * a1) * inv;
                *(u32x2*)(og + 32 * dt + 8 * g + 4 * h) = (u32x2){pk2(v0, v1), pk2(v2, v3)};
            }
    }
    __syncthreads();
}
DI void p6_attn_prompt(const Frame& F) {
#pragma unroll 1
    for (int j = 2 * F.bid; j < 2 * NB_P * NH * 16; j += ((j & 1) ? 2 * F.G - 1 : 1)) {
        const int item = j >> 1, bh = item >> 4, p = item & 15;
        attn_prompt_unit(F, bh, (j & 1) ? p : 31 - p);
    }
}

DI void cache_tile_to_image(const float* src, LAS uchar* img, int lrow, int lch) {
    const float* p = src + (size_t)lrow * (NH * DH) + lch * 4;
#pragma unroll
    for (int hf = 0; hf < 2; ++hf) {
        f32x4 r[8];
#pragma unroll
        for (int i = 0; i < 8; ++i) r[i] = __builtin_nontemporal_load((const f32x4*)(p + (size_t)(2 * (8 * hf + i)) * (NH * DH)));
#pragma unroll
        for (int i = 0; i < 8; ++i) { const int row = 2 * (8 * hf + i) + lrow;
            *(LAS u32x2*)(img + off_a((unsigned)row, (unsigned)(lch >> 1)) + 8 * (lch & 1)) = (u32x2){pk2(r[i][0], r[i][1]), pk2(r[i][2], r[i][3])}; }
    }
}
DI void attn_sample_unit(const Frame& F, int su) {
    const int lane = F.lane, w = F.wave, h = lane >> 5, c = lane & 31;
    const int b = su >> 3, head = su & 7;
    const FragAddr fa = make_frag_addr(lane);
    LAS uchar* kimg = F.lds + RING_OFF + w * 16384; LAS uchar* vimg = kimg + 8192;
    const float* c2 = wsp<float>(F, WS_C2S) + (size_t)su * SKV_S;
    const int rowq = MP + b * T_S + c;
    bf16x8 qf[8];
#pragma unroll
    for (int ks = 0; ks < 8; ++ks) qf[ks] = (bf16x8){0, 0, 0, 0, 0, 0, 0, 0};
    LAS uchar* qimg = F.lds + QIMG_OFF;
    { const int row = F.tid >> 4, ch = F.tid & 15;
      *(LAS u32x4*)(qimg + off_a((unsigned)row, (unsigned)ch)) = *(const u32x4*)(wsp<bf16>(F, WS_QB) + (size_t)(MP + b * T_S + row) * W1K + head * DH + ch * 8); }
    __syncthreads();
    const float cq2 = c2[PAST + c];
    float m = -1e30f, l = 0.f; f32x16 o[4];
#pragma unroll
    for (int dt = 0; dt < 4; ++dt)
#pragma unroll
        for (int i = 0; i < 16; ++i) o[dt][i] = 0.f;
    bf16x8 pf0, pf1;
    if (w == 0) {
        const bf16* kg = wsp<bf16>(F, WS_KB) + (size_t)(MP + b * T_S) * W1K + head * DH; const bf16* vg = wsp<bf16>(F, WS_VB) + (size_t)(MP + b * T_S) * W1K + head * DH;
#pragma unroll
        for (int i = 0; i < 8; ++i) { const int idx = lane + 64 * i, row = idx >> 4, ch = idx & 15;
            *(LAS u32x4*)(kimg + off_a((unsigned)row, (unsigned)ch)) = *(const u32x4*)(kg + (size_t)row * W1K + ch * 8);
            *(LAS u32x4*)(vimg + off_a((unsigned)row, (unsigned)ch)) = *(const u32x4*)(vg + (size_t)row * W1K + ch * 8); }
        f32x4 ckv[4];
#pragma unroll
        for (int g = 0; g < 4; ++g) ckv[g] = *(const f32x4*)(c2 + PAST + 8 * g + 4 * h);
        if (flash_qk<true>(true, qf, qimg, kimg, 0, ckv, cq2, 0, c, m, l, o, pf0, pf1, lane, fa)) flash_pv(vimg, 0, pf0, pf1, o, fa);
    }
    const float* kb = F.ck + ((size_t)b * PAST * NH + head) * DH; const float* vb = F.cv + ((size_t)b * PAST * NH + head) * DH;
    const int lrow = lane >> 5, lch = lane & 31;
    for (int jt = PAST / 32 - 1 - w; jt >= 0; jt -= NWAVES) {
        f32x4 ckv[4];
#pragma unroll
        for (int g = 0; g < 4; ++g) ckv[g] = *(const f32x4*)(c2 + 32 * jt + 8 * g + 4 * h);
        cache_tile_to_image(kb + (size_t)(32 * jt) * (NH * DH), kimg, lrow, lch);
        if (flash_qk<true>(false, qf, qimg, kimg, 0, ckv, cq2, 0, 0, m, l, o, pf0, pf1, lane, fa)) {
            cache_tile_to_image(vb + (size_t)(32 * jt) * (NH * DH), vimg, lrow, lch);
            flash_pv(vimg, 0, pf0, pf1, o, fa);
        }
    }
    LAS float* ms = (LAS float*)(F.lds + SCR_OFF);
    l += __shfl_xor(l, 32);
    if (h == 0) ms[w * 32 + c] = m;
    __syncthreads();
    float mg = ms[c];
#pragma unroll
    for (int j = 1; j < 8; ++j) mg = fmaxf(mg, ms[j * 32 + c]);
    const float a = fexp2(m - mg);
    if (h == 0) ms[256 + w * 32 + c] = l * a;
    LAS uchar* po = F.lds + RING_OFF + w * 16384;
#pragma unroll
    for (int dt = 0; dt < 4; ++dt)
#pragma unroll
        for (int g = 0; g < 4; ++g) { const unsigned chk = (unsigned)(8 * dt + 2 * g + h) ^ (unsigned)c;
            *(LAS f32x4*)(po + c * 512 + chk * 16) = (f32x4){o[dt][4 * g] * a, o[dt][4 * g + 1] * a, o[dt][4 * g + 2] * a, o[dt][4 * g + 3] * a}; }
    __syncthreads();
    float lt = 0.f;
#pragma unroll
    for (int j = 0; j < 8; ++j) lt += ms[256 + j * 32 + c];
    const float inv = 1.0f / lt;
    f32x4 s0 = {0.f, 0.f, 0.f, 0.f}, s1 = {0.f, 0.f, 0.f, 0.f};
#pragma unroll
    for (int j = 0; j < 8; ++j) { const LAS uchar* pj = F.lds + RING_OFF + j * 16384 + c * 512;
        s0 += *(const LAS f32x4*)(pj + (((unsigned)(4 * w + 2 * h) ^ (unsigned)c) * 16)); s1 += *(const LAS f32x4*)(pj + (((unsigned)(4 * w + 2 * h + 1) ^ (unsigned)c) * 16)); }
    s0 = s0 * inv; s1 = s1 * inv;
    u32x4 ow; ow[0] = pk2(s0[0], s0[1]); ow[1] = pk2(s0[2], s0[3]); ow[2] = pk2(s1[0], s1[1]); ow[3] = pk2(s1[2], s1[3]);
    *(u32x4*)(wsp<bf16>(F, WS_OB) + (size_t)rowq * W1K + head * DH + 16 * w + 8 * h) = ow;
    __syncthreads();
}
DI void p6_attn_sample(const Frame& F) { for (int su = F.bid; su < NB_S * NH; su += F.G) attn_sample_unit(F, su); }

DI void slab_row_sum(const Frame& F, const float* res, int srow, f32x4 (&v)[8]) {
    const f32x4* rv = (const f32x4*)res + F.lane;
#pragma unroll
    for (int j = 0; j < 8; ++j) v[j] = rv[64 * j];
#pragma unroll 2
    for (int ks = 0; ks < 8; ++ks) { const f32x4* sv = (const f32x4*)(wsp<float>(F, WS_T1) + ((size_t)ks * MS + srow) * D_MODEL) + F.lane;
#pragma unroll
        for (int j = 0; j < 8; ++j) v[j] += sv[64 * j]; }
}
DI void p_norm2(const Frame& F) {
    const int gw = F.bid * NWAVES + F.wave, NGW = F.G * NWAVES;
    for (int m = gw; m < MROWS; m += NGW) {
        float* x1r = wsp<float>(F, WS_X1) + (size_t)m * D_MODEL;
        f32x4 v[8];
        if (m < MP) { const f32x4* xv = (const f32x4*)x1r + F.lane;
#pragma unroll
            for (int j = 0; j < 8; ++j) v[j] = xv[64 * j]; }
        else { slab_row_sum(F, F.x_s + (size_t)(m - MP) * D_MODEL, m - MP, v);
#pragma unroll
            for (int j = 0; j < 8; ++j) ((f32x4*)x1r + F.lane)[64 * j] = v[j]; }
        float s = 0.f;
#pragma unroll
        for (int j = 0; j < 8; ++j) s += (v[j][0] * v[j][0] + v[j][1] * v[j][1]) + (v[j][2] * v[j][2] + v[j][3] * v[j][3]);
        const float rstd = 1.0f / sqrtf(wave_sum(s) * (1.0f / D_MODEL) + EPS);
        u32x2* o8 = (u32x2*)(wsp<bf16>(F, WS_H) + (size_t)m * D_MODEL) + F.lane; const f32x4* gv = (const f32x4*)F.norm2 + F.lane;
#pragma unroll
        for (int j = 0; j < 8; ++j) { const f32x4 hh = v[j] * rstd * gv[64 * j]; o8[64 * j] = (u32x2){pk2(hh[0], hh[1]), pk2(hh[2], hh[3])}; }
    }
}
DI void p_norm_final(const Frame& F) {
    const int gw = F.bid * NWAVES + F.wave, NGW = F.G * NWAVES;
    for (int m = gw; m < MROWS; m += NGW) {
        f32x4* xv = (f32x4*)(F.out + OUT_Y + (size_t)m * D_MODEL) + F.lane; const f32x4* gv = (const f32x4*)F.norm_f + F.lane;
        f32x4 v[8]; float s = 0.f;
        if (m < MP) {
#pragma unroll
            for (int j = 0; j < 8; ++j) v[j] = xv[64 * j]; }
        else slab_row_sum(F, wsp<float>(F, WS_X1) + (size_t)m * D_MODEL, m - MP, v);
#pragma unroll
        for (int j = 0; j < 8; ++j) s += (v[j][0] * v[j][0] + v[j][1] * v[j][1]) + (v[j][2] * v[j][2] + v[j][3] * v[j][3]);
        const float rstd = 1.0f / sqrtf(wave_sum(s) * (1.0f / D_MODEL) + EPS);
#pragma unroll
        for (int j = 0; j < 8; ++j) xv[64 * j] = v[j] * rstd * gv[64 * j];
    }
}

constexpr int N_PHASES = 14;
struct Args { const float* in[18]; float* out; uchar* ws; int ph_lo, ph_hi; };
__global__ void __launch_bounds__(NWAVES * 64, 2) fwd_kernel(Args args) {
    extern __shared__ __attribute__((aligned(16))) uchar lds_raw[];
    Frame F;
    F.lds = (LAS uchar*)lds_raw;
    F.tid = threadIdx.x; F.lane = F.tid & 63; F.wave = __builtin_amdgcn_readfirstlane(F.tid >> 6);
    F.G = gridDim.x; F.bid = blockIdx.x;
    F.x_p = args.in[0]; F.x_s = args.in[1]; F.ck = args.in[2]; F.cv = args.in[3]; F.clf = args.in[4]; F.st0 = args.in[5]; F.norm1 = args.in[6]; F.w_in = args.in[7]; F.b_fox = args.in[8];
    F.lb_logits = args.in[9]; F.gnorm = args.in[10]; F.w_pa = args.in[11]; F.w_pb = args.in[12]; F.w_o = args.in[13]; F.norm2 = args.in[14]; F.w1 = args.in[15]; F.w2 = args.in[16]; F.norm_f = args.in[17];
    F.out = args.out; F.ws = args.ws;
    for (int u = F.tid; u < (LDS_BYTES - LDSCTL_OFF) / 4; u += NWAVES * 64) ((LAS unsigned*)(F.lds + LDSCTL_OFF))[u] = 0u;
    __syncthreads();
    const int lo = args.ph_lo, hi = args.ph_hi;
    const bool multi = (hi - lo) > 1;
    XcdBarrier bar; bar.bar = (unsigned*)(F.ws + WS_CTL) + CW_BAR; bar.x = 0; bar.st = nullptr;
    if (multi) bar = xcd_barrier_post((unsigned*)(F.ws + WS_CTL) + CW_BAR, (volatile LAS unsigned*)(F.lds + MISC_OFF) + 8);
#ifndef PH_MASK
#define PH_MASK 0xffffffffu
#endif
#define IN(k) (((PH_MASK >> (k)) & 1u) && lo <= (k) && (k) < hi)
#define SEAM(k) do { if (IN(k) && IN((k) + 1)) xcd_barrier(bar); } while (0)
#ifndef DUP_MASK
#define DUP_MASK 0u
#endif
#define RUNPH(k, ...) if (IN(k)) { __VA_ARGS__ if ((DUP_MASK >> (k)) & 1u) { xcd_barrier(bar); __VA_ARGS__ } }
    LAS uchar* ring = F.lds + RING_OFF;

    RUNPH(0, { p0_prologue(F); }) SEAM(0);
    RUNPH(1, {
        pg8::Gemm g{wsp<bf16>(F, WS_H), wsp<bf16>(F, WS_WIN), MROWS, N_INP, D_MODEL}; pg8::StaticOrder S; S.init(MROWS, N_INP, F.G, F.bid);
        pg8::EpiInProj E{F.ws, F.out};
        pg8::gemm_phase<pg8::EpiInProj, pg8::StaticOrder, true, true>(ring, g, S, E);
    }) SEAM(1);
    RUNPH(2, { p2_scans(F); p3_hgrn_local(F); }) SEAM(2);
    RUNPH(3, { p4_hgrn_scan(F); }) SEAM(3);
    RUNPH(4, { p5_hgrn_out(F); }) SEAM(4);
    RUNPH(5, { p6_attn_prompt(F); }) SEAM(5);
    RUNPH(6, { p6_attn_sample(F); }) SEAM(6);
    RUNPH(7, {
        pg8::Gemm g{wsp<bf16>(F, WS_OA), wsp<bf16>(F, WS_WPA), MROWS, D_MODEL, W1K}; pg8::StaticOrder S; S.init(MROWS, D_MODEL, F.G, F.bid);
        pg8::EpiMix<0> E{wsp<bf16>(F, WS_G), wsp<float>(F, WS_T1), nullptr, 0};
        pg8::gemm_phase<pg8::EpiMix<0>, pg8::StaticOrder, true, true>(ring, g, S, E);
    }) SEAM(7);
    RUNPH(8, {
        pg8::Gemm g{wsp<bf16>(F, WS_OB), wsp<bf16>(F, WS_WPB), MROWS, D_MODEL, W1K}; pg8::StaticOrder S; S.init(MROWS, D_MODEL, F.G, F.bid);
        pg8::EpiMix<1> E{wsp<bf16>(F, WS_G), wsp<float>(F, WS_T1), wsp<bf16>(F, WS_MG), 0};
        pg8::gemm_phase<pg8::EpiMix<1>, pg8::StaticOrder, true, true>(ring, g, S, E);
    }) SEAM(8);
    RUNPH(9, {
        pg8::Gemm g{wsp<bf16>(F, WS_MG), wsp<bf16>(F, WS_WO), MROWS, D_MODEL, D_MODEL}; pg8::SplitOrder S; S.init(D_MODEL, D_MODEL, F.G, F.bid, 8);
        pg8::EpiResid E{F.x_p, wsp<float>(F, WS_X1), wsp<float>(F, WS_T1)};
        pg8::gemm_phase<pg8::EpiResid, pg8::SplitOrder, true, true>(ring, g, S, E);
    }) SEAM(9);
    RUNPH(10, { p_norm2(F); }) SEAM(10);
    RUNPH(11, {
        pg8::Gemm g{wsp<bf16>(F, WS_H), wsp<bf16>(F, WS_W1), MROWS, D_FF, D_MODEL}; pg8::StaticOrder S; S.init(MROWS, D_FF, F.G, F.bid);
        pg8::EpiMix<2> E{nullptr, nullptr, wsp<bf16>(F, WS_U), D_FF};
        pg8::gemm_phase<pg8::EpiMix<2>, pg8::StaticOrder, true, true>(ring, g, S, E);
    }) SEAM(11);
    RUNPH(12, {
        pg8::Gemm g{wsp<bf16>(F, WS_U), wsp<bf16>(F, WS_W2), MROWS, D_MODEL, D_FF}; pg8::SplitOrder S; S.init(D_MODEL, D_FF, F.G, F.bid, 8);
        pg8::EpiResid E{wsp<float>(F, WS_X1), F.out + OUT_Y, wsp<float>(F, WS_T1)};
        pg8::gemm_phase<pg8::EpiResid, pg8::SplitOrder, true, true>(ring, g, S, E);
    }) SEAM(12);
    RUNPH(13, { p_norm_final(F); })
#undef IN
#undef SEAM
}

#ifndef MK_ONE_LAUNCH
#define MK_ONE_LAUNCH 1
#endif
extern "C" void kernel_launch(void* const* d_in, const int* in_sizes, int n_in, void* d_out, int out_size, void* d_ws, size_t ws_size, hipStream_t stream) {
    static int grid = 0;
    if (grid == 0) {
        if (n_in != 18 || (size_t)out_size != OUT_END || ws_size < WS_END) { fprintf(stderr, "kernel_launch: unexpected sizes: n_in %d out %d ws %zu (need out %zu ws %zu)\n", n_in, out_size, ws_size, (size_t)OUT_END, (size_t)WS_END); grid = -1; return; }
        int dev = 0, cus = 0, per_cu = 0;
        if (hipGetDevice(&dev) != hipSuccess || hipDeviceGetAttribute(&cus, hipDeviceAttributeMultiprocessorCount, dev) != hipSuccess) { grid = -1; return; }
        if (hipFuncSetAttribute((const void*)fwd_kernel, hipFuncAttributeMaxDynamicSharedMemorySize, LDS_BYTES) != hipSuccess) { fprintf(stderr, "kernel_launch: hipFuncSetAttribute failed\n"); grid = -1; return; }
        if (hipOccupancyMaxActiveBlocksPerMultiprocessor(&per_cu, (const void*)fwd_kernel, NWAVES * 64, LDS_BYTES) != hipSuccess || per_cu < 1)
            fprintf(stderr, "kernel_launch: note: occupancy query reports %d workgroups per CU\n", per_cu);
        (void)hipGetLastError();
        grid = cus;
    }
    if (grid < 0) return;
    if (hipMemsetAsync((char*)d_ws + WS_CTL, 0, CTL_ZERO_BYTES, stream) != hipSuccess) { fprintf(stderr, "kernel_launch: memset failed\n"); return; }
    Args a{};
    for (int i = 0; i < 18; ++i) a.in[i] = (const float*)d_in[i];
    a.out = (float*)d_out; a.ws = (uchar*)d_ws;
#if MK_ONE_LAUNCH
    a.ph_lo = 0; a.ph_hi = N_PHASES;
    hipLaunchKernelGGL(fwd_kernel, dim3(grid), dim3(NWAVES * 64), LDS_BYTES, stream, a);
#else
    for (int p = 0; p < N_PHASES; ++p) { a.ph_lo = p; a.ph_hi = p + 1; hipLaunchKernelGGL(fwd_kernel, dim3(grid), dim3(NWAVES * 64), LDS_BYTES, stream, a); }
#endif
    const hipError_t le = hipPeekAtLastError();
    if (le != hipSuccess) fprintf(stderr, "kernel_launch: launch failed: %s\n", hipGetErrorName(le));
}
```

Baseline: 1.827 ms.

## Merge branch projections, split-K gate tiles, fold scans into in-proj, skip attention blocks

Concatenates the HGRN2 and FoX outputs so the two branch projections run as one K=2048 GEMM. A mid-K hook rescales the first half by g_A/g_B so a single accumulator yields the gated sum, and sample rows are reduced from split-K slabs. The in-projection gets a custom tile order that splits the wide gate columns with split-K, and the forget-gate prefix scans run on spare workgroups during that phase. It also precomputes per-row query norms and per-block key maxima to bound forgetting-attention logits and skip key blocks whose contribution is negligible. That skip is an approximation, and dividing by g_B risks numerical trouble when the gate is tiny.

```diff
diff --git a/kernel.hip b/kernel.hip
--- a/kernel.hip
+++ b/kernel.hip
@@ -77,7 +77,7 @@
 constexpr size_t MiB = 1u << 20;
 constexpr size_t WS_CTL = 0, CTL_ZERO_BYTES = 1 * MiB;
 constexpr size_t WS_WIN = 2 * MiB;
-constexpr size_t WS_WPA = 46 * MiB, WS_WPB = 50 * MiB;
+constexpr size_t WS_WP = 46 * MiB;
 constexpr size_t WS_WO = 54 * MiB;
 constexpr size_t WS_W1 = 62 * MiB;
 constexpr size_t WS_W2 = 94 * MiB;
@@ -89,16 +89,18 @@
 constexpr size_t WS_LB = 379 * MiB;
 constexpr size_t WS_C2P = 380 * MiB;
 constexpr size_t WS_C2S = 381 * MiB;
+constexpr size_t WS_QN = 379 * MiB + 65536;
 constexpr size_t WS_DEC = 386 * MiB;
 constexpr size_t WS_DS = 388 * MiB;
 constexpr size_t WS_SP = 532 * MiB;
-constexpr size_t WS_OA = 596 * MiB, WS_OB = 614 * MiB;
+constexpr size_t WS_OAB = 596 * MiB;
 constexpr size_t WS_T1 = 632 * MiB;
 constexpr size_t WS_MG = 704 * MiB;
 constexpr size_t WS_X1 = 740 * MiB;
 constexpr size_t WS_U = 812 * MiB;
 constexpr size_t WS_END = 956 * MiB;
 constexpr int CW_BAR = 4096;
+constexpr int CW_KMAX = 16384;
 constexpr size_t OUT_Y = 0, OUT_KP = (size_t)MROWS * 2048, OUT_VP = OUT_KP + (size_t)MP * 1024, OUT_LFP = OUT_VP + (size_t)MP * 1024, OUT_SP = OUT_LFP + (size_t)MP * 8,
                  OUT_KS = OUT_SP + (size_t)NB_P * NH * 128 * 128, OUT_VS = OUT_KS + (size_t)MS * 1024, OUT_LFS = OUT_VS + (size_t)MS * 1024, OUT_SS = OUT_LFS + (size_t)MS * 8,
                  OUT_END = OUT_SS + (size_t)NB_S * NH * 128 * 128;
@@ -274,6 +276,16 @@
     DI void operator()(const f32x4 (&acc)[2][2][4][2], const Unit& u0, int wr, int wc, int fr, int fq) const {
         Unit u = u0; asm volatile("" : "+s"(u.pm), "+s"(u.pn));
         { int ln; asm volatile("v_mbcnt_lo_u32_b32 %0, -1, 0\n\tv_mbcnt_hi_u32_b32 %0, -1, %0" : "=v"(ln)); fr = ln & 15; fq = ln >> 4; }
+        if (u.ks >= 0) {
+            float* sl = (float*)(ws + WS_T1) + (size_t)u.ks * (768u * 4096u) + (size_t)((u.pm - 33) * BM + wr * 64 + fr) * 4096 + (u.pn - 28) * BM + wc * 32 + 8 * fq;
+#pragma unroll
+            for (int ai = 0; ai < 2; ++ai)
+#pragma unroll
+                for (int m = 0; m < 4; ++m)
+#pragma unroll
+                    for (int bj = 0; bj < 2; ++bj) { float* t = sl + (size_t)(ai * HALF + m * 16) * 4096 + bj * HALF; *(f32x4*)t = acc[ai][bj][m][0]; *(f32x4*)(t + 4) = acc[ai][bj][m][1]; }
+            return;
+        }
         const int grp = u.pn < 28 ? (u.pn >> 2) : 7;
         const int ld = (grp == 7) ? 4096 : 1024;
         const int cg0 = ((grp == 7) ? (u.pn - 28) : (u.pn & 3)) * BM + wc * 32 + 8 * fq;
@@ -321,6 +333,20 @@
     }
 };
 
+struct InProjOrder {
+    StaticOrder a; int G, c;
+    __device__ __forceinline__ void init(int G_, int c_) { a.init(33 * BM, N_INP, G_, c_); G = G_; c = c_; }
+    __device__ __forceinline__ bool next(int i, Unit& u) const {
+        const int L = i * G + c;
+        if (L >= 1536 + 192) return false;
+        int pm, pn; a.map(L < a.nwg ? L : 0, pm, pn);
+        if (L < a.nwg) { u = Unit{pm, pn, 0, 0, -1}; return true; }
+        if (L < 1536) { const int r = L - a.nwg; u = Unit{33 + r / 28, r % 28, 0, 0, -1}; return true; }
+        const int s = L - 1536, ks = s & 3, tile = s >> 2; u = Unit{33 + tile / 16, 28 + tile % 16, 8 * ks, 8, ks}; return true;
+    }
+    __device__ __forceinline__ void a_ready(const Unit&) const {}
+    __device__ __forceinline__ void done(const Unit&) const {}
+};
 template <int MODE> struct EpiMix {
     static constexpr bool PERM = true, AFTER_DRAIN = false, MID = false;
     const bf16* G; float* T1; bf16* O; int ld;
@@ -355,6 +381,45 @@
                     }
                 }
             }
+    }
+};
+
+struct EpiMerge {
+    static constexpr bool PERM = true, AFTER_DRAIN = false, MID = true;
+    const bf16* G; bf16* MG; float* slab;
+    DI int tmid(const Unit& u) const { return (u.ks < 0) ? (W1K / BK) : -1; }
+    DI void mid(f32x4 (&acc)[2][2][4][2], const Unit& u0, int wr, int wc, int fr, int fq) const {
+        Unit u = u0; asm volatile("" : "+s"(u.pm), "+s"(u.pn));
+        { int ln; asm volatile("v_mbcnt_lo_u32_b32 %0, -1, 0\n\tv_mbcnt_hi_u32_b32 %0, -1, %0" : "=v"(ln)); fr = ln & 15; fq = ln >> 4; }
+        const int row0 = u.pm * BM + wr * 64 + fr, col0 = u.pn * BM + wc * 32 + 8 * fq;
+#pragma unroll
+        for (int ai = 0; ai < 2; ++ai)
+#pragma unroll
+            for (int m = 0; m < 4; ++m) { const bf16* gr = G + (size_t)(row0 + ai * HALF + m * 16) * 4096 + col0;
+#pragma unroll
+                for (int bj = 0; bj < 2; ++bj) { float ga[8], gb[8]; unpack8(*(const u32x4*)(gr + bj * HALF), ga); unpack8(*(const u32x4*)(gr + 2048 + bj * HALF), gb);
+#pragma unroll
+                    for (int e = 0; e < 4; ++e) { acc[ai][bj][m][0][e] *= ga[e] * frcp(fmaxf(gb[e], 1e-30f)); acc[ai][bj][m][1][e] *= ga[4 + e] * frcp(fmaxf(gb[4 + e], 1e-30f)); } } }
+    }
+    DI void operator()(const f32x4 (&acc)[2][2][4][2], const Unit& u0, int wr, int wc, int fr, int fq) const {
+        Unit u = u0; asm volatile("" : "+s"(u.pm), "+s"(u.pn));
+        { int ln; asm volatile("v_mbcnt_lo_u32_b32 %0, -1, 0\n\tv_mbcnt_hi_u32_b32 %0, -1, %0" : "=v"(ln)); fr = ln & 15; fq = ln >> 4; }
+        const int row0 = u.pm * BM + wr * 64 + fr, col0 = u.pn * BM + wc * 32 + 8 * fq;
+        const int goff = (u.ks >= 0 && u.ks < 4) ? 0 : 2048;
+        float* sl = slab + (size_t)(u.ks < 0 ? 0 : u.ks) * ((size_t)MS * 2048) - (size_t)MP * 2048;
+#pragma unroll
+        for (int ai = 0; ai < 2; ++ai)
+#pragma unroll
+            for (int m = 0; m < 4; ++m) { const int r = row0 + ai * HALF + m * 16;
+#pragma unroll
+                for (int bj = 0; bj < 2; ++bj) { const int c = col0 + bj * HALF;
+                    float g[8]; unpack8(*(const u32x4*)(G + (size_t)r * 4096 + goff + c), g);
+                    float v[8];
+#pragma unroll
+                    for (int e = 0; e < 4; ++e) { v[e] = acc[ai][bj][m][0][e] * g[e]; v[4 + e] = acc[ai][bj][m][1][e] * g[4 + e]; }
+                    if (u.ks < 0) { u32x4 w; w[0] = pk2(v[0], v[1]); w[1] = pk2(v[2], v[3]); w[2] = pk2(v[4], v[5]); w[3] = pk2(v[6], v[7]); *(u32x4*)(MG + (size_t)r * 2048 + c) = w; }
+                    else { float* t = sl + (size_t)r * 2048 + c; *(f32x4*)t = (f32x4){v[0], v[1], v[2], v[3]}; *(f32x4*)(t + 4) = (f32x4){v[4], v[5], v[6], v[7]}; }
+                } }
     }
 };
 
@@ -479,7 +544,7 @@
 template <class T> DI T* wsp(const Frame& F, size_t off) { return (T*)(F.ws + off); }
 DI const float* xrow(const Frame& F, int row) { return row < MP ? F.x_p + (size_t)row * D_MODEL : F.x_s + (size_t)(row - MP) * D_MODEL; }
 
-DI void p0_transpose_item(const float* W, int ldw, int K, bf16* WT, int nblk, int shift_from, int shift, LAS uchar* img, const FragAddr& fa, int item, int lane) {
+DI void p0_transpose_item(const float* W, int ldw, int ldt, bf16* WT, int nblk, int shift_from, int shift, LAS uchar* img, const FragAddr& fa, int item, int lane) {
     const int kb = item / nblk, nb = item % nblk, k0 = 64 * kb, n0 = 64 * nb, n0s = n0 + (n0 >= shift_from ? shift : 0);
     const float* src = W + (size_t)(k0 + (lane >> 4)) * ldw + n0s + 4 * (lane & 15);
     f32x4 r[16];
@@ -487,11 +552,11 @@
     for (int i = 0; i < 16; ++i) r[i] = *(const f32x4*)(src + (size_t)(4 * i) * ldw);
 #pragma unroll
     for (int i = 0; i < 16; ++i) *(LAS u32x2*)(img + off_a((unsigned)(4 * i + (lane >> 4)), (unsigned)((lane & 15) >> 1)) + 8 * (lane & 1)) = (u32x2){pk2(r[i][0], r[i][1]), pk2(r[i][2], r[i][3])};
-    bf16* dst = WT + (size_t)(n0 + (lane & 31)) * K + k0 + 8 * (lane >> 5);
+    bf16* dst = WT + (size_t)(n0 + (lane & 31)) * ldt + k0 + 8 * (lane >> 5);
 #pragma unroll
     for (int c = 0; c < 2; ++c)
 #pragma unroll
-        for (int ks = 0; ks < 4; ++ks) { const bf16x8 v = frag_tr<false>(img, fa, 0, c, ks); *(bf16x8*)(dst + (size_t)(32 * c) * K + 16 * ks) = v; }
+        for (int ks = 0; ks < 4; ++ks) { const bf16x8 v = frag_tr<false>(img, fa, 0, c, ks); *(bf16x8*)(dst + (size_t)(32 * c) * ldt + 16 * ks) = v; }
 }
 template <bool WITH_FL> DI void rms_row_bf16(const Frame& F, const float* xr, const float* g, bf16* orow, int row) {
     const f32x4* xv = (const f32x4*)xr + F.lane; const f32x4* gv = (const f32x4*)g + F.lane;
@@ -535,8 +600,8 @@
     for (int it = gw; it < NITEMS; it += NGW) {
         int r = it;
         if (r < I_IN) { p0_transpose_item(F.w_in, N_IN, D_MODEL, wsp<bf16>(F, WS_WIN), N_INP / 64, COL_FL, 8, img, fa, r, F.lane); continue; } r -= I_IN;
-        if (r < I_PA) { p0_transpose_item(F.w_pa, D_MODEL, W1K, wsp<bf16>(F, WS_WPA), D_MODEL / 64, 1 << 30, 0, img, fa, r, F.lane); continue; } r -= I_PA;
-        if (r < I_PA) { p0_transpose_item(F.w_pb, D_MODEL, W1K, wsp<bf16>(F, WS_WPB), D_MODEL / 64, 1 << 30, 0, img, fa, r, F.lane); continue; } r -= I_PA;
+        if (r < I_PA) { p0_transpose_item(F.w_pa, D_MODEL, D_MODEL, wsp<bf16>(F, WS_WP), D_MODEL / 64, 1 << 30, 0, img, fa, r, F.lane); continue; } r -= I_PA;
+        if (r < I_PA) { p0_transpose_item(F.w_pb, D_MODEL, D_MODEL, wsp<bf16>(F, WS_WP) + W1K, D_MODEL / 64, 1 << 30, 0, img, fa, r, F.lane); continue; } r -= I_PA;
         if (r < I_O) { p0_transpose_item(F.w_o, D_MODEL, D_MODEL, wsp<bf16>(F, WS_WO), D_MODEL / 64, 1 << 30, 0, img, fa, r, F.lane); continue; } r -= I_O;
         if (r < I_1) { p0_transpose_item(F.w1, D_FF, D_MODEL, wsp<bf16>(F, WS_W1), D_FF / 64, 1 << 30, 0, img, fa, r, F.lane); continue; } r -= I_1;
         p0_transpose_item(F.w2, D_MODEL, D_FF, wsp<bf16>(F, WS_W2), D_MODEL / 64, 1 << 30, 0, img, fa, r, F.lane);
@@ -574,59 +639,151 @@
 #pragma unroll
     for (int h = 0; h < 8; ++h) tot[h] = wave_sum(a[h]);
 }
-DI void p2_scans(const Frame& F) {
-    const int gw = F.bid * NWAVES + F.wave;
-    if (gw >= (NB_P + NB_S) * 8) return;
-    const int sq = gw >> 3, seg = gw & 7;
+DI void scan_seg512(const float* src, float (&carry)[8], float* dst, size_t dstride, int j0, int lane) {
+    f32x4 a[8], b[8];
+#pragma unroll
+    for (int r = 0; r < 8; ++r) { const float* p = src + (size_t)(8 * lane + r) * 8; a[r] = *(const f32x4*)p; b[r] = *(const f32x4*)(p + 4); }
+#pragma unroll
+    for (int r = 1; r < 8; ++r) { a[r] += a[r - 1]; b[r] += b[r - 1]; }
+    float off[8];
+#pragma unroll
+    for (int h = 0; h < 8; ++h) {
+        const float own = (h < 4) ? a[7][h & 3] : b[7][h & 3];
+        float inc = own;
+#pragma unroll
+        for (int o = 1; o < 64; o <<= 1) { const float t = __shfl_up(inc, o); if (lane >= o) inc += t; }
+        off[h] = carry[h] + (inc - own);
+        carry[h] += __shfl(inc, 63);
+    }
+#pragma unroll
+    for (int h = 0; h < 8; ++h) {
+        float* d = dst + (size_t)h * dstride + j0 + 8 * lane;
+        f32x4 lo, hi;
+#pragma unroll
+        for (int r = 0; r < 4; ++r) { lo[r] = (((h < 4) ? a[r][h & 3] : b[r][h & 3]) + off[h]) * LOG2E; hi[r] = (((h < 4) ? a[4 + r][h & 3] : b[4 + r][h & 3]) + off[h]) * LOG2E; }
+        *(f32x4*)d = lo; *(f32x4*)(d + 4) = hi;
+    }
+}
+DI void scan_task(const Frame& F, int task) {
+    const int sq = task >> 3, seg = task & 7;
     float carry[8];
     const float* lfb = wsp<float>(F, WS_LFB);
     if (sq < NB_P) { const float* src = lfb + (size_t)sq * SEQ * 8;
         sum_rows(src, seg * 512, carry, F.lane);
-        scan_rows(src + (size_t)seg * 512 * 8, 512, carry, wsp<float>(F, WS_C2P) + (size_t)sq * 8 * SEQ, SEQ, seg * 512, F.lane); }
+        scan_seg512(src + (size_t)seg * 512 * 8, carry, wsp<float>(F, WS_C2P) + (size_t)sq * 8 * SEQ, SEQ, seg * 512, F.lane); }
     else { const int b = sq - NB_P; float* dst = wsp<float>(F, WS_C2S) + (size_t)b * 8 * SKV_S; const float* src = F.clf + (size_t)b * PAST * 8;
         sum_rows(src, seg * 512, carry, F.lane);
-        scan_rows(src + (size_t)seg * 512 * 8, 512, carry, dst, SKV_S, seg * 512, F.lane);
+        scan_seg512(src + (size_t)seg * 512 * 8, carry, dst, SKV_S, seg * 512, F.lane);
         if (seg == 7) scan_rows(lfb + (size_t)(MP + b * T_S) * 8, T_S, carry, dst, SKV_S, PAST, F.lane); }
 }
-
+constexpr int N_SCAN_TASKS = (NB_P + NB_S) * 8;
+DI void unpack8x(const u32x4 w, float (&f)[8]) { f[0] = bf_lo(w[0]); f[1] = bf_hi(w[0]); f[2] = bf_lo(w[1]); f[3] = bf_hi(w[1]); f[4] = bf_lo(w[2]); f[5] = bf_hi(w[2]); f[6] = bf_lo(w[3]); f[7] = bf_hi(w[3]); }
+DI void p_attn_stats(const Frame& F) {
+    const int lane = F.lane;
+    float* qn = wsp<float>(F, WS_QN); float* md = qn + 16 * SEQ; unsigned* kmax = (unsigned*)(F.ws + WS_CTL) + CW_KMAX;
+    LAS float* red = (LAS float*)(F.lds + SCR_OFF);
+    for (int r0 = F.bid * 32; r0 < MP; r0 += F.G * 32) {
+        float kmx = 0.f;
+#pragma unroll
+        for (int rr = 0; rr < 4; ++rr) {
+            const int row = r0 + 4 * F.wave + rr;
+            const size_t o = (size_t)row * W1K + 16 * lane;
+            float qv[16], kv[16];
+            { float t[8]; unpack8x(*(const u32x4*)(wsp<bf16>(F, WS_QB) + o), t);
+#pragma unroll
+              for (int e = 0; e < 8; ++e) qv[e] = t[e];
+              unpack8x(*(const u32x4*)(wsp<bf16>(F, WS_QB) + o + 8), t);
+#pragma unroll
+              for (int e = 0; e < 8; ++e) qv[8 + e] = t[e];
+              unpack8x(*(const u32x4*)(wsp<bf16>(F, WS_KB) + o), t);
+#pragma unroll
+              for (int e = 0; e < 8; ++e) kv[e] = t[e];
+              unpack8x(*(const u32x4*)(wsp<bf16>(F, WS_KB) + o + 8), t);
+#pragma unroll
+              for (int e = 0; e < 8; ++e) kv[8 + e] = t[e]; }
+            float qq = 0.f, kk = 0.f, qk = 0.f;
+#pragma unroll
+            for (int e = 0; e < 16; ++e) { qq += qv[e] * qv[e]; kk += kv[e] * kv[e]; qk += qv[e] * kv[e]; }
+#pragma unroll
+            for (int o2 = 1; o2 < 8; o2 <<= 1) { qq += __shfl_xor(qq, o2); kk += __shfl_xor(kk, o2); qk += __shfl_xor(qk, o2); }
+            kmx = fmaxf(kmx, sqrtf(kk));
+            if ((lane & 7) == 0) { const int head = lane >> 3, b = row >> 12, t = row & (SEQ - 1), bh = b * NH + head;
+                qn[(size_t)bh * SEQ + t] = sqrtf(qq); md[(size_t)bh * SEQ + t] = qk; }
+        }
+        if ((lane & 7) == 0) red[F.wave * 8 + (lane >> 3)] = kmx;
+        __syncthreads();
+        if (F.tid < 8) { float v = red[F.tid];
+#pragma unroll
+            for (int w = 1; w < 8; ++w) v = fmaxf(v, red[w * 8 + F.tid]);
+            const int b = r0 >> 12, t = r0 & (SEQ - 1);
+            atomicMax(kmax + (b * NH + F.tid) * 32 + (t >> 7), __float_as_uint(v)); }
+        __syncthreads();
+    }
+}
+DI void p_combine_gate(const Frame& F) {
+    const int gid = F.bid * 512 + F.tid, NT = F.G * 512;
+    const float* sl = wsp<float>(F, WS_T1); bf16* G = wsp<bf16>(F, WS_G) + (size_t)(33 * 256) * 4096;
+    for (int i = gid; i < 768 * 4096 / 8; i += NT) {
+        f32x4 a = *(const f32x4*)(sl + (size_t)i * 8), b = *(const f32x4*)(sl + (size_t)i * 8 + 4);
+#pragma unroll
+        for (int ks = 1; ks < 4; ++ks) { a += *(const f32x4*)(sl + (size_t)ks * (768u * 4096u) + (size_t)i * 8); b += *(const f32x4*)(sl + (size_t)ks * (768u * 4096u) + (size_t)i * 8 + 4); }
+        u32x4 w; w[0] = pk2(fsigmoid(a[0]), fsigmoid(a[1])); w[1] = pk2(fsigmoid(a[2]), fsigmoid(a[3])); w[2] = pk2(fsigmoid(b[0]), fsigmoid(b[1])); w[3] = pk2(fsigmoid(b[2]), fsigmoid(b[3]));
+        *(u32x4*)(G + (size_t)i * 8) = w;
+    }
+}
 DI void unit_rc(int u, int& row0, int& head) { if (u < NU_P) { const int bh = u >> 7, c = u & 127; row0 = (bh >> 3) * SEQ + c * CHK; head = bh & 7; } else { const int su = u - NU_P; row0 = MP + (su >> 3) * T_S; head = su & 7; } }
 constexpr int HG_QT = 0, HG_KT = 8192, HG_KP = 16384, HG_V = 24576, HG_SP = 32768;
-template <bool WRITE_DEC> DI void hgrn_prep(const Frame& F, int u, int tl, LAS uchar* base) {
+struct HgPre { f32x4 lf[4]; u32x2 q[4]; u32x4 v[2]; };
+DI void hgrn_load(const Frame& F, int u, int tl, HgPre& P) {
     int row0, head; unit_rc(u, row0, head);
-    if (tl < 128) {
-        const int d = tl;
-        const float* lfp = wsp<float>(F, WS_LFA) + (size_t)row0 * W1K + head * DH + d; const bf16* qp = wsp<bf16>(F, WS_QA) + (size_t)row0 * W1K + head * DH + d;
-        float lf[CHK], bb[CHK], q[CHK];
-#pragma unroll
-        for (int t = 0; t < CHK; ++t) { lf[t] = lfp[(size_t)t * W1K]; q[t] = __uint_as_float((unsigned)qp[(size_t)t * W1K] << 16); }
-        float b = 0.f;
-#pragma unroll
-        for (int t = 0; t < CHK; ++t) { b += lf[t]; bb[t] = b; }
-        const float bend = b;
-#pragma unroll
-        for (int t = 0; t < CHK; ++t) {
-            const float k = 1.0f - fexp(lf[t]);
-            const float qt = q[t] * fexp(bb[t]), kt = k * fexp(-bb[t]), kp = k * fexp(bend - bb[t]);
-            const unsigned a = off_a((unsigned)t, (unsigned)(d >> 3)) + (unsigned)(d & 7) * 2u;
-            *(LAS unsigned short*)(base + HG_QT + a) = (unsigned short)(pk2(qt, 0.f) & 0xffffu);
-            *(LAS unsigned short*)(base + HG_KT + a) = (unsigned short)(pk2(kt, 0.f) & 0xffffu);
-            *(LAS unsigned short*)(base + HG_KP + a) = (unsigned short)(pk2(kp, 0.f) & 0xffffu);
-        }
-        if (WRITE_DEC) wsp<float>(F, WS_DEC)[(size_t)u * DH + d] = fexp(bend);
-    } else {
-        const int t2 = tl - 128; const bf16* vp = wsp<bf16>(F, WS_VA) + (size_t)row0 * W1K + head * DH;
-#pragma unroll
-        for (int i = 0; i < 4; ++i) { const int idx = t2 + 128 * i, row = idx >> 4, ch = idx & 15;
-            *(LAS u32x4*)(base + HG_V + off_a((unsigned)row, (unsigned)ch)) = *(const u32x4*)(vp + (size_t)row * W1K + ch * 8); }
-    }
+    const int cg = tl & 31, rg = tl >> 5;
+    const size_t o = (size_t)(row0 + 4 * rg) * W1K + head * DH + 4 * cg;
+#pragma unroll
+    for (int r = 0; r < 4; ++r) { P.lf[r] = *(const f32x4*)(wsp<float>(F, WS_LFA) + o + (size_t)r * W1K); P.q[r] = *(const u32x2*)(wsp<bf16>(F, WS_QA) + o + (size_t)r * W1K); }
+#pragma unroll
+    for (int i = 0; i < 2; ++i) { const int idx = tl + 256 * i, row = idx >> 4, ch = idx & 15; P.v[i] = *(const u32x4*)(wsp<bf16>(F, WS_VA) + (size_t)(row0 + row) * W1K + head * DH + ch * 8); }
+}
+DI void hgrn_stage1(HgPre& P, int tl, LAS float* tot) {
+    P.lf[1] += P.lf[0]; P.lf[2] += P.lf[1]; P.lf[3] += P.lf[2];
+    *(LAS f32x4*)(tot + (tl >> 5) * DH + 4 * (tl & 31)) = P.lf[3];
+}
+template <bool WRITE_DEC> DI void hgrn_stage2(const Frame& F, int u, int tl, const HgPre& P, LAS uchar* base, const LAS float* tot) {
+    const int cg = tl & 31, rg = tl >> 5;
+    f32x4 pre = {0.f, 0.f, 0.f, 0.f}, bend = {0.f, 0.f, 0.f, 0.f};
+#pragma unroll
+    for (int g = 0; g < 8; ++g) { const f32x4 t = *(const LAS f32x4*)(tot + g * DH + 4 * cg); bend += t; if (g < rg) pre += t; }
+#pragma unroll
+    for (int r = 0; r < 4; ++r) {
+        const f32x4 b = pre + P.lf[r];
+        const f32x4 lf = (r == 0) ? P.lf[0] : (f32x4)(P.lf[r] - P.lf[r > 0 ? r - 1 : 0]);
+        const float q0 = bf_lo(P.q[r][0]), q1 = bf_hi(P.q[r][0]), q2 = bf_lo(P.q[r][1]), q3 = bf_hi(P.q[r][1]);
+        float qt[4], kt[4], kp[4];
+        const float qq[4] = {q0, q1, q2, q3};
+#pragma unroll
+        for (int e = 0; e < 4; ++e) { const float k = 1.0f - fexp(lf[e]); qt[e] = qq[e] * fexp(b[e]); kt[e] = k * fexp(-b[e]); kp[e] = k * fexp(bend[e] - b[e]); }
+        const unsigned a = off_a((unsigned)(4 * rg + r), (unsigned)(cg >> 1)) + 8u * (cg & 1);
+        *(LAS u32x2*)(base + HG_QT + a) = (u32x2){pk2(qt[0], qt[1]), pk2(qt[2], qt[3])};
+        *(LAS u32x2*)(base + HG_KT + a) = (u32x2){pk2(kt[0], kt[1]), pk2(kt[2], kt[3])};
+        *(LAS u32x2*)(base + HG_KP + a) = (u32x2){pk2(kp[0], kp[1]), pk2(kp[2], kp[3])};
+    }
+    if (WRITE_DEC && rg == 0) *(f32x4*)(wsp<float>(F, WS_DEC) + (size_t)u * DH + 4 * cg) = (f32x4){fexp(bend[0]), fexp(bend[1]), fexp(bend[2]), fexp(bend[3])};
+#pragma unroll
+    for (int i = 0; i < 2; ++i) { const int idx = tl + 256 * i, row = idx >> 4, ch = idx & 15; *(LAS u32x4*)(base + HG_V + off_a((unsigned)row, (unsigned)ch)) = P.v[i]; }
 }
 DI void p3_hgrn_local(const Frame& F) {
     const int hw = F.wave >> 2, wl = F.wave & 3, tl = F.tid & 255, lane = F.lane, h = lane >> 5;
     LAS uchar* base = F.lds + RING_OFF + hw * 65536;
+    LAS float* tot = (LAS float*)(F.lds + QIMG_OFF) + hw * (8 * DH);
     const FragAddr fa = make_frag_addr(lane);
-    for (int it = F.bid; it < NU / 2; it += F.G) {
+    HgPre P;
+    int it = F.bid;
+    if (it < NU / 2) hgrn_load(F, 2 * it + hw, tl, P);
+    for (; it < NU / 2; it += F.G) {
         const int u = 2 * it + hw;
-        hgrn_prep<true>(F, u, tl, base);
+        hgrn_stage1(P, tl, tot);
+        __syncthreads();
+        hgrn_stage2<true>(F, u, tl, P, base, tot);
+        if (it + F.G < NU / 2) hgrn_load(F, 2 * (it + F.G) + hw, tl, P);
         __syncthreads();
         float* ds = wsp<float>(F, WS_DS) + (size_t)u * (DH * DH);
         const int dt = wl;
@@ -674,24 +831,34 @@
     const int hw = F.wave >> 2, wl = F.wave & 3, tl = F.tid & 255, lane = F.lane, h = lane >> 5, t = lane & 31;
     LAS uchar* base = F.lds + RING_OFF + hw * 65536;
     LAS float* red = (LAS float*)(F.lds + SCR_OFF) + hw * 128;
+    LAS float* tot = (LAS float*)(F.lds + QIMG_OFF) + hw * (8 * DH);
     const FragAddr fa = make_frag_addr(lane);
-    for (int it = F.bid; it < NU / 2; it += F.G) {
+    HgPre P; u32x4 spr[8];
+#define HG_LOAD_SP(uu) do { if ((uu) < NU_P) { const bf16* sp_ = wsp<bf16>(F, WS_SP) + (size_t)(uu) * (DH * DH); _Pragma("unroll") for (int i = 0; i < 8; ++i) { const int idx = tl + 256 * i; spr[i] = *(const u32x4*)(sp_ + (size_t)(idx >> 4) * DH + (idx & 15) * 8); } } } while (0)
+    int it = F.bid;
+    if (it < NU / 2) { hgrn_load(F, 2 * it + hw, tl, P); HG_LOAD_SP(2 * it + hw); }
+    for (; it < NU / 2; it += F.G) {
         const int u = 2 * it + hw;
         int row0, head; unit_rc(u, row0, head);
-        hgrn_prep<false>(F, u, tl, base);
+        hgrn_stage1(P, tl, tot);
+        __syncthreads();
+        hgrn_stage2<false>(F, u, tl, P, base, tot);
         if (u < NU_P) {
-            const bf16* sp = wsp<bf16>(F, WS_SP) + (size_t)u * (DH * DH);
-#pragma unroll
-            for (int i = 0; i < 8; ++i) { const int idx = tl + 256 * i, row = idx >> 4, ch = idx & 15;
-                *(LAS u32x4*)(base + HG_SP + off_a((unsigned)row, (unsigned)ch)) = *(const u32x4*)(sp + (size_t)row * DH + ch * 8); }
+#pragma unroll
+            for (int i = 0; i < 8; ++i) { const int idx = tl + 256 * i, row = idx >> 4, ch = idx & 15; *(LAS u32x4*)(base + HG_SP + off_a((unsigned)row, (unsigned)ch)) = spr[i]; }
         } else {
             const float* sp = F.st0 + (size_t)(u - NU_P) * (DH * DH);
 #pragma unroll
             for (int i = 0; i < 16; ++i) { const int idx = tl + 256 * i, row = idx >> 5, c4 = idx & 31; const f32x4 v = *(const f32x4*)(sp + (size_t)row * DH + c4 * 4);
                 *(LAS u32x2*)(base + HG_SP + off_a((unsigned)row, (unsigned)(c4 >> 1)) + 8 * (c4 & 1)) = (u32x2){pk2(v[0], v[1]), pk2(v[2], v[3])}; }
         }
+        if (it + F.G < NU / 2) { hgrn_load(F, 2 * (it + F.G) + hw, tl, P); HG_LOAD_SP(2 * (it + F.G) + hw); }
         __syncthreads();
         const int et = wl;
+        const bf16* ga = wsp<bf16>(F, WS_GA) + (size_t)(row0 + t) * W1K + head * DH; bf16* oa = wsp<bf16>(F, WS_OAB) + (size_t)(row0 + t) * 2048 + head * DH;
+        u32x2 gw2[4];
+#pragma unroll
+        for (int g = 0; g < 4; ++g) gw2[g] = *(const u32x2*)(ga + 32 * et + 8 * g + 4 * h);
         bf16x8 qf[8];
 #pragma unroll
         for (int ks = 0; ks < 8; ++ks) qf[ks] = frag_row(base + HG_QT, fa, 0, ks);
@@ -712,18 +879,18 @@
         ss += __shfl_xor(ss, 32);
         if (h == 0) red[wl * 32 + t] = ss;
         __syncthreads();
-        const float tot = (red[t] + red[32 + t]) + (red[64 + t] + red[96 + t]);
-        const float rstd = 1.0f / sqrtf(tot * (1.0f / DH) + EPS);
-        const bf16* ga = wsp<bf16>(F, WS_GA) + (size_t)(row0 + t) * W1K + head * DH; bf16* oa = wsp<bf16>(F, WS_OA) + (size_t)(row0 + t) * W1K + head * DH;
+        const float totss = (red[t] + red[32 + t]) + (red[64 + t] + red[96 + t]);
+        const float rstd = 1.0f / sqrtf(totss * (1.0f / DH) + EPS);
 #pragma unroll
         for (int g = 0; g < 4; ++g) {
             const int e0 = 32 * et + 8 * g + 4 * h;
-            const f32x4 gn = *(const f32x4*)(F.gnorm + e0); const u32x2 gw2 = *(const u32x2*)(ga + e0);
-            const float v0 = o[4 * g + 0] * rstd * gn[0] * bf_lo(gw2[0]), v1 = o[4 * g + 1] * rstd * gn[1] * bf_hi(gw2[0]), v2 = o[4 * g + 2] * rstd * gn[2] * bf_lo(gw2[1]), v3 = o[4 * g + 3] * rstd * gn[3] * bf_hi(gw2[1]);
+            const f32x4 gn = *(const f32x4*)(F.gnorm + e0);
+            const float v0 = o[4 * g + 0] * rstd * gn[0] * bf_lo(gw2[g][0]), v1 = o[4 * g + 1] * rstd * gn[1] * bf_hi(gw2[g][0]), v2 = o[4 * g + 2] * rstd * gn[2] * bf_lo(gw2[g][1]), v3 = o[4 * g + 3] * rstd * gn[3] * bf_hi(gw2[g][1]);
             *(u32x2*)(oa + e0) = (u32x2){pk2(v0, v1), pk2(v2, v3)};
         }
         __syncthreads();
     }
+#undef HG_LOAD_SP
 }
 
 template <bool QLDS> DI bool flash_qk(const bool MASK, const bf16x8 (&qf)[8], LAS uchar* qimg, LAS uchar* kimg, int R0, const f32x4 (&ckv)[4], float cq2, int kabs0, int qabs, float& m, float& l, f32x16 (&o)[4], bf16x8& pf0, bf16x8& pf1, int lane, const FragAddr& fa) {
@@ -775,6 +942,18 @@
     const bf16* Vg = wsp<bf16>(F, WS_VB) + (size_t)b * SEQ * W1K + head * DH;
     const float* c2 = wsp<float>(F, WS_C2P) + (size_t)bh * SEQ;
     const int q0 = qb * 128, qabs = q0 + 32 * wq + c, nit = qb + 1;
+    int it_lo;
+    { const float* qn = wsp<float>(F, WS_QN) + (size_t)bh * SEQ; const float* mdg = qn + 16 * SEQ;
+      float QN = fmaxf(qn[q0 + lane], qn[q0 + 64 + lane]), MD = fminf(mdg[q0 + lane], mdg[q0 + 64 + lane]);
+#pragma unroll
+      for (int o2 = 1; o2 < 64; o2 <<= 1) { QN = fmaxf(QN, __shfl_xor(QN, o2)); MD = fminf(MD, __shfl_xor(MD, o2)); }
+      const int blk = lane < nit ? lane : 0;
+      const float kmx = __uint_as_float(((const unsigned*)(F.ws + WS_CTL) + CW_KMAX)[bh * 32 + blk]);
+      const float bound = QN * kmx * 1.001f + c2[q0] - c2[blk * 128 + 127];
+      const bool active = (lane < nit) && !(bound < MD - 160.f);
+      const unsigned long long bal = __ballot(active);
+      it_lo = bal ? (int)__builtin_ctzll(bal) : nit - 1;
+      if (it_lo > nit - 1) it_lo = nit - 1; }
     bf16x8 qf[8];
 #pragma unroll
     for (int ks = 0; ks < 8; ++ks) qf[ks] = *(const bf16x8*)(Qg + (size_t)qabs * W1K + 16 * ks + 8 * h);
@@ -791,8 +970,8 @@
         const unsigned a = (unsigned)(key >> 6) * 16384u + off_a((unsigned)(key & 63), (unsigned)ch); *(LAS u32x4*)(sb_ + a) = kr[i]; *(LAS u32x4*)(sb_ + 32768 + a) = vr[i]; } if (tid < 32) *((LAS f32x4*)(F.lds + SCR_OFF + 1024) + (sx) * 32 + tid) = cr; } while (0)
     AP_LOAD(nit - 1); AP_WRITE((nit - 1) & 1);
     __syncthreads();
-    for (int it = nit - 1; it >= 0; --it) {
-        const bool more = it > 0;
+    for (int it = nit - 1; it >= it_lo; --it) {
+        const bool more = it > it_lo;
         if (more) AP_LOAD(it - 1);
         LAS uchar* sb = F.lds + RING_OFF + (it & 1) * 65536;
         LAS uchar* kimg = sb + wk * 16384; LAS uchar* vimg = sb + 32768 + wk * 16384;
@@ -827,7 +1006,7 @@
         float lt = l * a0 + ml[1] * a1;
         lt += __shfl_xor(lt, 32);
         const float inv = 1.0f / lt;
-        bf16* og = wsp<bf16>(F, WS_OB) + (size_t)(b * SEQ + qabs) * W1K + head * DH;
+        bf16* og = wsp<bf16>(F, WS_OAB) + (size_t)(b * SEQ + qabs) * 2048 + W1K + head * DH;
 #pragma unroll
         for (int dt = 0; dt < 4; ++dt)
 #pragma unroll
@@ -929,7 +1108,7 @@
         s0 += *(const LAS f32x4*)(pj + (((unsigned)(4 * w + 2 * h) ^ (unsigned)c) * 16)); s1 += *(const LAS f32x4*)(pj + (((unsigned)(4 * w + 2 * h + 1) ^ (unsigned)c) * 16)); }
     s0 = s0 * inv; s1 = s1 * inv;
     u32x4 ow; ow[0] = pk2(s0[0], s0[1]); ow[1] = pk2(s0[2], s0[3]); ow[2] = pk2(s1[0], s1[1]); ow[3] = pk2(s1[2], s1[3]);
-    *(u32x4*)(wsp<bf16>(F, WS_OB) + (size_t)rowq * W1K + head * DH + 16 * w + 8 * h) = ow;
+    *(u32x4*)(wsp<bf16>(F, WS_OAB) + (size_t)rowq * 2048 + W1K + head * DH + 16 * w + 8 * h) = ow;
     __syncthreads();
 }
 DI void p6_attn_sample(const Frame& F) { for (int su = F.bid; su < NB_S * NH; su += F.G) attn_sample_unit(F, su); }
@@ -942,6 +1121,21 @@
     for (int ks = 0; ks < 8; ++ks) { const f32x4* sv = (const f32x4*)(wsp<float>(F, WS_T1) + ((size_t)ks * MS + srow) * D_MODEL) + F.lane;
 #pragma unroll
         for (int j = 0; j < 8; ++j) v[j] += sv[64 * j]; }
+}
+DI void p_combine_mg(const Frame& F) {
+    const int gw = F.bid * NWAVES + F.wave, NGW = F.G * NWAVES;
+    for (int m = gw; m < MS; m += NGW) {
+        f32x4 v[8];
+#pragma unroll
+        for (int j = 0; j < 8; ++j) v[j] = (f32x4){0.f, 0.f, 0.f, 0.f};
+#pragma unroll 2
+        for (int ks = 0; ks < 8; ++ks) { const f32x4* sv = (const f32x4*)(wsp<float>(F, WS_T1) + ((size_t)ks * MS + m) * D_MODEL) + F.lane;
+#pragma unroll
+            for (int j = 0; j < 8; ++j) v[j] += sv[64 * j]; }
+        u32x2* o8 = (u32x2*)(wsp<bf16>(F, WS_MG) + (size_t)(MP + m) * D_MODEL) + F.lane;
+#pragma unroll
+        for (int j = 0; j < 8; ++j) o8[64 * j] = (u32x2){pk2(v[j][0], v[j][1]), pk2(v[j][2], v[j][3])};
+    }
 }
 DI void p_norm2(const Frame& F) {
     const int gw = F.bid * NWAVES + F.wave, NGW = F.G * NWAVES;
@@ -1010,25 +1204,22 @@
 
     RUNPH(0, { p0_prologue(F); }) SEAM(0);
     RUNPH(1, {
-        pg8::Gemm g{wsp<bf16>(F, WS_H), wsp<bf16>(F, WS_WIN), MROWS, N_INP, D_MODEL}; pg8::StaticOrder S; S.init(MROWS, N_INP, F.G, F.bid);
+        pg8::Gemm g{wsp<bf16>(F, WS_H), wsp<bf16>(F, WS_WIN), MROWS, N_INP, D_MODEL}; pg8::InProjOrder S; S.init(F.G, F.bid);
         pg8::EpiInProj E{F.ws, F.out};
-        pg8::gemm_phase<pg8::EpiInProj, pg8::StaticOrder, true, true>(ring, g, S, E);
+        pg8::gemm_phase<pg8::EpiInProj, pg8::InProjOrder, true, true>(ring, g, S, E);
+        if (F.bid >= 192) { const int task = (F.bid - 192) * NWAVES + F.wave; if (task < N_SCAN_TASKS) scan_task(F, task); }
     }) SEAM(1);
-    RUNPH(2, { p2_scans(F); p3_hgrn_local(F); }) SEAM(2);
+    RUNPH(2, { p_combine_gate(F); p_attn_stats(F); p3_hgrn_local(F); }) SEAM(2);
     RUNPH(3, { p4_hgrn_scan(F); }) SEAM(3);
     RUNPH(4, { p5_hgrn_out(F); }) SEAM(4);
     RUNPH(5, { p6_attn_prompt(F); }) SEAM(5);
     RUNPH(6, { p6_attn_sample(F); }) SEAM(6);
     RUNPH(7, {
-        pg8::Gemm g{wsp<bf16>(F, WS_OA), wsp<bf16>(F, WS_WPA), MROWS, D_MODEL, W1K}; pg8::StaticOrder S; S.init(MROWS, D_MODEL, F.G, F.bid);
-        pg8::EpiMix<0> E{wsp<bf16>(F, WS_G), wsp<float>(F, WS_T1), nullptr, 0};
-        pg8::gemm_phase<pg8::EpiMix<0>, pg8::StaticOrder, true, true>(ring, g, S, E);
+        pg8::Gemm g{wsp<bf16>(F, WS_OAB), wsp<bf16>(F, WS_WP), MROWS, D_MODEL, D_MODEL}; pg8::SplitOrder S; S.init(D_MODEL, D_MODEL, F.G, F.bid, 8);
+        pg8::EpiMerge E{wsp<bf16>(F, WS_G), wsp<bf16>(F, WS_MG), wsp<float>(F, WS_T1)};
+        pg8::gemm_phase<pg8::EpiMerge, pg8::SplitOrder, true, true>(ring, g, S, E);
     }) SEAM(7);
-    RUNPH(8, {
-        pg8::Gemm g{wsp<bf16>(F, WS_OB), wsp<bf16>(F, WS_WPB), MROWS, D_MODEL, W1K}; pg8::StaticOrder S; S.init(MROWS, D_MODEL, F.G, F.bid);
-        pg8::EpiMix<1> E{wsp<bf16>(F, WS_G), wsp<float>(F, WS_T1), wsp<bf16>(F, WS_MG), 0};
-        pg8::gemm_phase<pg8::EpiMix<1>, pg8::StaticOrder, true, true>(ring, g, S, E);
-    }) SEAM(8);
+    RUNPH(8, { p_combine_mg(F); }) SEAM(8);
     RUNPH(9, {
         pg8::Gemm g{wsp<bf16>(F, WS_MG), wsp<bf16>(F, WS_WO), MROWS, D_MODEL, D_MODEL}; pg8::SplitOrder S; S.init(D_MODEL, D_MODEL, F.G, F.bid, 8);
         pg8::EpiResid E{F.x_p, wsp<float>(F, WS_X1), wsp<float>(F, WS_T1)};
```

After: 1.662 ms. 9.0% less time.
